# Kernel optimization log

Measured on AMD Instinct MI355X. Metric: run time of the kernel, lower is better.

The kernel has to match this reference:

```python
"""One inference step (2 trunk layers) of a hybrid chunk-causal streaming encoder.

Each layer: x += W_out [DiffAttn | mLSTM | ChunkMLP](RMSNorm(x) W_in);  x += PEER(RMSNorm(x)).
A final RMSNorm follows the stack. Two request groups share all weights:
  (i)  x_prompt (BATCH, SEQ, D_MODEL): first SEQ frames of new streams, no history.
  (ii) x_sample (DEC_BATCH, DEC_SEQ, D_MODEL): next frames of running streams with caches.

Cache / state inputs (leading DEPTH axis, then DEC_BATCH):
  cache_k          (DEPTH, DEC_BATCH, PAST_LEN, DA_HEADS, 2*DA_HEAD_DIM)  differential-attn keys [k1|k2]
  cache_v          (DEPTH, DEC_BATCH, PAST_LEN, DA_HEADS, DA_VDIM)
  state_mlstm_c    (DEPTH, DEC_BATCH, ML_HEADS, ML_HEAD_DIM, ML_HEAD_DIM)  C[key_dim, value_dim]
  state_mlstm_n    (DEPTH, DEC_BATCH, ML_HEADS, ML_HEAD_DIM)
  state_mlstm_m    (DEPTH, DEC_BATCH, ML_HEADS)                          running-max stabiliser
  state_mlstm_conv (DEPTH, DEC_BATCH, ML_CONV-1, ML_WIDTH)               last conv input rows

Returned tuple:
  y_prompt        (BATCH, SEQ, D_MODEL)
  y_sample        (DEC_BATCH, DEC_SEQ, D_MODEL)
  new_k_prompt    (DEPTH, BATCH, SEQ, DA_HEADS, 2*DA_HEAD_DIM)
  new_v_prompt    (DEPTH, BATCH, SEQ, DA_HEADS, DA_VDIM)
  new_c_prompt    (DEPTH, BATCH, ML_HEADS, ML_HEAD_DIM, ML_HEAD_DIM)
  new_n_prompt    (DEPTH, BATCH, ML_HEADS, ML_HEAD_DIM)
  new_m_prompt    (DEPTH, BATCH, ML_HEADS)
  new_conv_prompt (DEPTH, BATCH, ML_CONV-1, ML_WIDTH)
  new_k_sample    (DEPTH, DEC_BATCH, DEC_SEQ, DA_HEADS, 2*DA_HEAD_DIM)
  new_v_sample    (DEPTH, DEC_BATCH, DEC_SEQ, DA_HEADS, DA_VDIM)
  new_c_sample    (DEPTH, DEC_BATCH, ML_HEADS, ML_HEAD_DIM, ML_HEAD_DIM)
  new_n_sample    (DEPTH, DEC_BATCH, ML_HEADS, ML_HEAD_DIM)
  new_m_sample    (DEPTH, DEC_BATCH, ML_HEADS)
  new_conv_sample (DEPTH, DEC_BATCH, ML_CONV-1, ML_WIDTH)
  new_cmv_sample  (DEPTH, DEC_BATCH, DEC_SEQ, CM_WIDTH)   chunk-MLP v rows opening a new 128-chunk
"""
import math
import jax, jax.numpy as jnp
from jax import lax
import numpy as np

D_MODEL = 1024
BATCH = 4
SEQ = 4096
DEPTH = 2
DEC_BATCH = 8
DEC_SEQ = 64
PAST_LEN = 1024

CHUNK = 64
DA_HEADS = 4
DA_HEAD_DIM = 64
DA_VDIM = 2 * DA_HEAD_DIM
DA_WIDTH = DA_HEADS * DA_VDIM
ML_HEADS = 4
ML_HEAD_DIM = 64
ML_WIDTH = ML_HEADS * ML_HEAD_DIM
ML_CONV = 4
CM_GROUPS = 4
CM_WIDTH = 256
CM_GROUP_DIM = CM_WIDTH // CM_GROUPS
CM_CHUNK = 128
MIX_WIDTH = DA_WIDTH + ML_WIDTH + CM_WIDTH
SPLIT_SIZES = (DA_WIDTH, DA_WIDTH, DA_WIDTH, ML_WIDTH, ML_WIDTH, ML_WIDTH, ML_HEADS, ML_HEADS, CM_WIDTH, CM_WIDTH)
IN_WIDTH = sum(SPLIT_SIZES)
PEER_HEADS = 8
PEER_KEYS = 128
PEER_EXPERTS = PEER_KEYS * PEER_KEYS
PEER_QDIM = 256
PEER_HALF = PEER_QDIM // 2
PEER_TOPK = 16
PEER_BLOCK = 128
REL_BUCKETS = 32
REL_MAX_DIST = 128
QBLOCK = 128
EPS = 1e-6
NEG_INF = -1e30


def rmsnorm(x, g):
    xf = x.astype(jnp.float32)
    y = xf * lax.rsqrt(jnp.mean(xf * xf, axis=-1, keepdims=True) + EPS)
    return (y * g.astype(jnp.float32)).astype(x.dtype)


def split_proj(p):
    offs = [int(o) for o in np.cumsum(SPLIT_SIZES)[:-1]]
    return jnp.split(p, offs, axis=-1)


def rel_bucket(rel):
    half = REL_BUCKETS // 2
    max_exact = half // 2
    ret = jnp.where(rel > 0, half, 0)
    n = jnp.abs(rel)
    nf = jnp.maximum(n, 1).astype(jnp.float32)
    large = max_exact + (jnp.log(nf / max_exact) / math.log(REL_MAX_DIST / max_exact)
                         * (half - max_exact)).astype(jnp.int32)
    large = jnp.minimum(large, half - 1)
    return ret + jnp.where(n < max_exact, n, large)


def rel_bias(q_pos, k_pos, table):
    b = rel_bucket(k_pos[None, :] - q_pos[:, None])
    return jnp.transpose(table[b], (2, 0, 1)).astype(jnp.float32)


def diff_weights(q, k, bias, mask, lam):
    s = jnp.einsum('bqhcd,bkhcd->bhcqk', q, k).astype(jnp.float32) * (DA_HEAD_DIM ** -0.5)
    s = s + bias[None, :, None]
    if mask is not None:
        s = jnp.where(mask, s, NEG_INF)
    p = jax.nn.softmax(s, axis=-1)
    return p[:, :, 0] - lam * p[:, :, 1]


def diff_attention_prompt(q, k, v, rel_table, lam):
    B, S = q.shape[0], q.shape[1]
    nb = S // QBLOCK
    kk = k.reshape(B, S, DA_HEADS, 2, DA_HEAD_DIM)
    k_pos = jnp.arange(S)
    qb = jnp.moveaxis(q.reshape(B, nb, QBLOCK, DA_HEADS, 2, DA_HEAD_DIM), 1, 0)

    def block(args):
        qi, bi = args
        q_pos = bi * QBLOCK + jnp.arange(QBLOCK)
        mask = (k_pos[None, :] // CHUNK) <= (q_pos[:, None] // CHUNK)
        a = diff_weights(qi, kk, rel_bias(q_pos, k_pos, rel_table), mask, lam)
        return jnp.einsum('bhqk,bkhv->bqhv', a.astype(v.dtype), v)

    o = lax.map(block, (qb, jnp.arange(nb)))
    return jnp.moveaxis(o, 0, 1).reshape(B, S, DA_HEADS, DA_VDIM)


def diff_attention_step(q, k_all, v_all, rel_table, lam, past_len):
    B, L = q.shape[0], q.shape[1]
    K = k_all.shape[1]
    kk = k_all.reshape(B, K, DA_HEADS, 2, DA_HEAD_DIM)
    q_pos = past_len + jnp.arange(L)
    k_pos = jnp.arange(K)
    a = diff_weights(q, kk, rel_bias(q_pos, k_pos, rel_table), None, lam)
    return jnp.einsum('bhqk,bkhv->bqhv', a.astype(v_all.dtype), v_all)


def causal_conv(x, prev, w, b):
    L = x.shape[1]
    xp = jnp.concatenate([prev, x], axis=1)
    y = b
    for i in range(ML_CONV):
        y = y + xp[:, i:i + L] * w[i]
    return y, xp[:, xp.shape[1] - (ML_CONV - 1):]


def mlstm_chunk(state, inp):
    C, n, m = state
    q, k, v, ig, lf = inp
    L = q.shape[2]
    F = jnp.cumsum(lf, axis=-1)
    causal = jnp.tril(jnp.ones((L, L), dtype=bool))
    D = jnp.where(causal, F[..., :, None] - F[..., None, :] + ig[..., None, :], NEG_INF)
    inter = F + m[..., None]
    m_t = jnp.maximum(inter, jnp.max(D, axis=-1))
    Sw = jnp.einsum('bhtd,bhsd->bhts', q, k) * jnp.exp(D - m_t[..., None])
    iw = jnp.exp(inter - m_t)
    num = jnp.einsum('bhts,bhsv->bhtv', Sw, v) + iw[..., None] * jnp.einsum('bhtd,bhdv->bhtv', q, C)
    den = jnp.sum(Sw, axis=-1) + iw * jnp.einsum('bhtd,bhd->bht', q, n)
    h = num / jnp.maximum(jnp.abs(den), jnp.exp(-m_t))[..., None]
    FL = F[..., -1]
    tail = FL[..., None] - F + ig
    m_new = jnp.maximum(FL + m, jnp.max(tail, axis=-1))
    wc = jnp.exp(FL + m - m_new)
    ws = jnp.exp(tail - m_new[..., None])
    C_new = wc[..., None, None] * C + jnp.einsum('bhs,bhsd,bhsv->bhdv', ws, k, v)
    n_new = wc[..., None] * n + jnp.einsum('bhs,bhsd->bhd', ws, k)
    return (C_new, n_new, m_new), h


def peer(x2d, w_q, sub_keys, u_tab, v_tab):
    T = x2d.shape[0]
    Tp = ((T + PEER_BLOCK - 1) // PEER_BLOCK) * PEER_BLOCK
    xb = jnp.pad(x2d, ((0, Tp - T), (0, 0))).reshape(Tp // PEER_BLOCK, PEER_BLOCK, D_MODEL)
    keys = sub_keys.astype(jnp.float32)

    def block(xi):
        q = (xi @ w_q).astype(jnp.float32).reshape(PEER_BLOCK, PEER_HEADS, PEER_QDIM)
        q = q * lax.rsqrt(jnp.mean(q * q, axis=-1, keepdims=True) + EPS)
        q = q.reshape(PEER_BLOCK, PEER_HEADS, 2, PEER_HALF)
        s = jnp.einsum('thcd,hckd->thck', q, keys)
        v1, i1 = lax.top_k(s[:, :, 0], PEER_TOPK)
        v2, i2 = lax.top_k(s[:, :, 1], PEER_TOPK)
        cand = (v1[..., :, None] + v2[..., None, :]).reshape(PEER_BLOCK, PEER_HEADS, PEER_TOPK * PEER_TOPK)
        vs, ci = lax.top_k(cand, PEER_TOPK)
        e = (jnp.take_along_axis(i1, ci // PEER_TOPK, axis=-1) * PEER_KEYS
             + jnp.take_along_axis(i2, ci % PEER_TOPK, axis=-1))
        g = jax.nn.softmax(vs, axis=-1)
        act = jax.nn.gelu(jnp.einsum('thkd,td->thk', u_tab[e], xi).astype(jnp.float32), approximate=False)
        return jnp.einsum('thk,thkd->td', (g * act).astype(v_tab.dtype), v_tab[e])

    y = lax.map(block, xb).reshape(Tp, D_MODEL)
    return y[:T]


def layer(x, past, l, rel_table, norm1_g, w_in, da_lambda, da_subln_g, ml_conv_w, ml_conv_b,
          ml_wq, ml_wk, ml_gate_b, ml_norm_g, ml_skip, cm_norm_g, cm_ws, cm_b, w_out,
          norm2_g, peer_wq, peer_keys, peer_u, peer_v):
    B, L = x.shape[0], x.shape[1]
    f32 = jnp.float32
    lam_init = 0.8 - 0.6 * math.exp(-0.3 * l)
    xn = rmsnorm(x, norm1_g)
    qa, ka, va, mc, mv, mo, mi, mf, cu, cv = split_proj(xn @ w_in)

    q = qa.reshape(B, L, DA_HEADS, 2, DA_HEAD_DIM)
    k_rows = ka.reshape(B, L, DA_HEADS, 2 * DA_HEAD_DIM)
    v_rows = va.reshape(B, L, DA_HEADS, DA_VDIM)
    lp = da_lambda.astype(f32)
    lam = jnp.exp(jnp.sum(lp[0] * lp[1])) - jnp.exp(jnp.sum(lp[2] * lp[3])) + lam_init
    if past is None:
        o_da = diff_attention_prompt(q, k_rows, v_rows, rel_table, lam)
    else:
        past_k, past_v = past[0], past[1]
        k_all = jnp.concatenate([past_k, k_rows], axis=1)
        v_all = jnp.concatenate([past_v, v_rows], axis=1)
        o_da = diff_attention_step(q, k_all, v_all, rel_table, lam, past_k.shape[1])
    o_da = (rmsnorm(o_da, da_subln_g) * (1.0 - lam_init)).reshape(B, L, DA_WIDTH)

    prev = jnp.zeros((B, ML_CONV - 1, ML_WIDTH), x.dtype) if past is None else past[5]
    cc, conv_new = causal_conv(mc, prev, ml_conv_w, ml_conv_b)
    cc = jax.nn.silu(cc)
    cch = cc.reshape(B, L, ML_HEADS, ML_HEAD_DIM)
    qm = jnp.einsum('blhd,hde->bhle', cch, ml_wq).astype(f32)
    km = jnp.einsum('blhd,hde->bhle', cch, ml_wk).astype(f32) * (ML_HEAD_DIM ** -0.5)
    vm = jnp.transpose(mv.reshape(B, L, ML_HEADS, ML_HEAD_DIM), (0, 2, 1, 3)).astype(f32)
    ig = jnp.transpose((mi + ml_gate_b[0]).astype(f32), (0, 2, 1))
    lf = jax.nn.log_sigmoid(jnp.transpose((mf + ml_gate_b[1]).astype(f32), (0, 2, 1)))
    if past is None:
        nc = L // CHUNK
        state0 = (jnp.zeros((B, ML_HEADS, ML_HEAD_DIM, ML_HEAD_DIM), f32),
                  jnp.zeros((B, ML_HEADS, ML_HEAD_DIM), f32),
                  jnp.zeros((B, ML_HEADS), f32))

        def to_chunks(t):
            return jnp.moveaxis(t.reshape(t.shape[:2] + (nc, CHUNK) + t.shape[3:]), 2, 0)

        (C_new, n_new, m_new), hs = lax.scan(
            mlstm_chunk, state0,
            (to_chunks(qm), to_chunks(km), to_chunks(vm), to_chunks(ig), to_chunks(lf)))
        h = jnp.moveaxis(hs, 0, 2).reshape(B, ML_HEADS, L, ML_HEAD_DIM)
    else:
        (C_new, n_new, m_new), h = mlstm_chunk(
            (past[2].astype(f32), past[3].astype(f32), past[4].astype(f32)), (qm, km, vm, ig, lf))
    h = jnp.transpose(h, (0, 2, 1, 3))
    hn = rmsnorm(h, ml_norm_g.reshape(ML_HEADS, ML_HEAD_DIM)).reshape(B, L, ML_WIDTH).astype(x.dtype)
    o_ml = (hn + ml_skip * cc) * jax.nn.sigmoid(mo)

    u = jax.nn.gelu(cu, approximate=False)
    vcm = rmsnorm(jax.nn.gelu(cv, approximate=False), cm_norm_g)
    ws = cm_ws * jnp.tril(jnp.ones((CM_CHUNK, CM_CHUNK), cm_ws.dtype))
    vg = vcm.reshape(B, L, CM_GROUPS, CM_GROUP_DIM)
    if past is None:
        nchunk = L // CM_CHUNK
        vgc = vg.reshape(B, nchunk, CM_CHUNK, CM_GROUPS, CM_GROUP_DIM)
        mixed = jnp.einsum('gts,bnsgd->bntgd', ws, vgc) + cm_b.T[None, None, :, :, None]
        mixed = mixed.reshape(B, L, CM_WIDTH)
    else:
        mixed = jnp.einsum('gts,bsgd->btgd', ws[:, :L, :L], vg) + cm_b[:, :L].T[None, :, :, None]
        mixed = mixed.reshape(B, L, CM_WIDTH)
    o_cm = u * mixed

    x = x + jnp.concatenate([o_da, o_ml, o_cm], axis=-1) @ w_out
    xn2 = rmsnorm(x, norm2_g).reshape(B * L, D_MODEL)
    x = x + peer(xn2, peer_wq, peer_keys, peer_u, peer_v).reshape(B, L, D_MODEL)
    if past is None:
        return x, (k_rows, v_rows, C_new, n_new, m_new, conv_new)
    return x, (k_rows, v_rows, C_new, n_new, m_new, conv_new, vcm)


def setup_inputs(seed: int = 0) -> dict:
    key = jax.random.key(seed)
    ks = jax.random.split(key, 32)
    nrm = jax.random.normal
    f32 = jnp.float32
    fb = jnp.linspace(3.0, 6.0, ML_HEADS, dtype=f32)
    gate_b = jnp.stack([0.1 * nrm(ks[12], (DEPTH, ML_HEADS), f32),
                        fb[None, :] + 0.1 * nrm(ks[13], (DEPTH, ML_HEADS), f32)], axis=1)
    return {
        "x_prompt": nrm(ks[0], (BATCH, SEQ, D_MODEL), f32),
        "x_sample": nrm(ks[1], (DEC_BATCH, DEC_SEQ, D_MODEL), f32),
        "cache_k": nrm(ks[2], (DEPTH, DEC_BATCH, PAST_LEN, DA_HEADS, 2 * DA_HEAD_DIM), f32),
        "cache_v": nrm(ks[3], (DEPTH, DEC_BATCH, PAST_LEN, DA_HEADS, DA_VDIM), f32),
        "state_mlstm_c": 0.3 * nrm(ks[4], (DEPTH, DEC_BATCH, ML_HEADS, ML_HEAD_DIM, ML_HEAD_DIM), f32),
        "state_mlstm_n": 0.3 * nrm(ks[5], (DEPTH, DEC_BATCH, ML_HEADS, ML_HEAD_DIM), f32),
        "state_mlstm_m": 0.5 * nrm(ks[6], (DEPTH, DEC_BATCH, ML_HEADS), f32),
        "state_mlstm_conv": nrm(ks[7], (DEPTH, DEC_BATCH, ML_CONV - 1, ML_WIDTH), f32),
        "norm1_g": 1.0 + 0.1 * nrm(ks[8], (DEPTH, D_MODEL), f32),
        "w_in": nrm(ks[9], (DEPTH, D_MODEL, IN_WIDTH), f32) * D_MODEL ** -0.5,
        "da_lambda": 0.1 * nrm(ks[10], (DEPTH, 4, DA_HEAD_DIM), f32),
        "da_subln_g": 1.0 + 0.1 * nrm(ks[11], (DEPTH, DA_VDIM), f32),
        "rel_bias_table": 0.5 * nrm(ks[14], (REL_BUCKETS, DA_HEADS), f32),
        "ml_conv_w": nrm(ks[15], (DEPTH, ML_CONV, ML_WIDTH), f32) * ML_CONV ** -0.5,
        "ml_conv_b": 0.05 * nrm(ks[16], (DEPTH, ML_WIDTH), f32),
        "ml_wq": nrm(ks[17], (DEPTH, ML_HEADS, ML_HEAD_DIM, ML_HEAD_DIM), f32) * ML_HEAD_DIM ** -0.5,
        "ml_wk": nrm(ks[18], (DEPTH, ML_HEADS, ML_HEAD_DIM, ML_HEAD_DIM), f32) * ML_HEAD_DIM ** -0.5,
        "ml_gate_b": gate_b,
        "ml_norm_g": 1.0 + 0.1 * nrm(ks[19], (DEPTH, ML_WIDTH), f32),
        "ml_skip": 1.0 + 0.1 * nrm(ks[20], (DEPTH, ML_WIDTH), f32),
        "cm_norm_g": 1.0 + 0.1 * nrm(ks[21], (DEPTH, CM_WIDTH), f32),
        "cm_ws": nrm(ks[22], (DEPTH, CM_GROUPS, CM_CHUNK, CM_CHUNK), f32) * CM_CHUNK ** -0.5,
        "cm_b": 1.0 + 0.1 * nrm(ks[23], (DEPTH, CM_GROUPS, CM_CHUNK), f32),
        "w_out": nrm(ks[24], (DEPTH, MIX_WIDTH, D_MODEL), f32) * MIX_WIDTH ** -0.5,
        "norm2_g": 1.0 + 0.1 * nrm(ks[25], (DEPTH, D_MODEL), f32),
        "peer_wq": nrm(ks[26], (DEPTH, D_MODEL, PEER_HEADS * PEER_QDIM), f32) * D_MODEL ** -0.5,
        "peer_keys": nrm(ks[27], (DEPTH, PEER_HEADS, 2, PEER_KEYS, PEER_HALF), f32) * PEER_HALF ** -0.5,
        "peer_u": nrm(ks[28], (DEPTH, PEER_EXPERTS, D_MODEL), f32) * D_MODEL ** -0.5,
        "peer_v": 0.1 * nrm(ks[29], (DEPTH, PEER_EXPERTS, D_MODEL), f32),
        "final_g": 1.0 + 0.1 * nrm(ks[30], (D_MODEL,), f32),
    }


def reference(x_prompt, x_sample, cache_k, cache_v, state_mlstm_c, state_mlstm_n, state_mlstm_m,
              state_mlstm_conv, norm1_g, w_in, da_lambda, da_subln_g, rel_bias_table, ml_conv_w,
              ml_conv_b, ml_wq, ml_wk, ml_gate_b, ml_norm_g, ml_skip, cm_norm_g, cm_ws, cm_b,
              w_out, norm2_g, peer_wq, peer_keys, peer_u, peer_v, final_g):
    hp, hs = x_prompt, x_sample
    st_p, st_s = [], []
    for l in range(DEPTH):
        lw = (norm1_g[l], w_in[l], da_lambda[l], da_subln_g[l], ml_conv_w[l], ml_conv_b[l],
              ml_wq[l], ml_wk[l], ml_gate_b[l], ml_norm_g[l], ml_skip[l], cm_norm_g[l], cm_ws[l],
              cm_b[l], w_out[l], norm2_g[l], peer_wq[l], peer_keys[l], peer_u[l], peer_v[l])
        hp, sp = layer(hp, None, l, rel_bias_table, *lw)
        past = (cache_k[l], cache_v[l], state_mlstm_c[l], state_mlstm_n[l], state_mlstm_m[l],
                state_mlstm_conv[l])
        hs, ss = layer(hs, past, l, rel_bias_table, *lw)
        st_p.append(sp)
        st_s.append(ss)
    y_prompt = rmsnorm(hp, final_g)
    y_sample = rmsnorm(hs, final_g)
    new_k_prompt = jnp.stack([s[0] for s in st_p])
    new_v_prompt = jnp.stack([s[1] for s in st_p])
    new_c_prompt = jnp.stack([s[2] for s in st_p])
    new_n_prompt = jnp.stack([s[3] for s in st_p])
    new_m_prompt = jnp.stack([s[4] for s in st_p])
    new_conv_prompt = jnp.stack([s[5] for s in st_p])
    new_k_sample = jnp.stack([s[0] for s in st_s])
    new_v_sample = jnp.stack([s[1] for s in st_s])
    new_c_sample = jnp.stack([s[2] for s in st_s])
    new_n_sample = jnp.stack([s[3] for s in st_s])
    new_m_sample = jnp.stack([s[4] for s in st_s])
    new_conv_sample = jnp.stack([s[5] for s in st_s])
    new_cmv_sample = jnp.stack([s[6] for s in st_s])
    return (y_prompt, y_sample, new_k_prompt, new_v_prompt, new_c_prompt, new_n_prompt, new_m_prompt,
            new_conv_prompt, new_k_sample, new_v_sample, new_c_sample, new_n_sample, new_m_sample,
            new_conv_sample, new_cmv_sample)
```

## Files before the change

### kernel.hip

```cpp
#include <hip/hip_runtime.h>
#include <hip/hip_cooperative_groups.h>
#include <cstdio>
#include <cstdint>

namespace cg = cooperative_groups;

typedef unsigned short bf16_t;
typedef __attribute__((ext_vector_type(8))) __bf16 bf16x8;
typedef __attribute__((ext_vector_type(2))) __bf16 bf16x2;
typedef __attribute__((ext_vector_type(16))) float f32x16;
typedef __attribute__((ext_vector_type(2))) float f32x2;

#define D_MODEL 1024
#define NTOK 16896
#define NPROMPT 16384
#define SEQ 4096
#define NIN 2816
#define EPS 1e-6f
#define LOG2E 1.4426950408889634f
#define SKEYS 1088
#define NCU_UNITS 1056

constexpr size_t O_Y_P = 0;
constexpr size_t O_Y_S = O_Y_P + 16777216;
constexpr size_t O_K_P = O_Y_S + 524288;
constexpr size_t O_V_P = O_K_P + 16777216;
constexpr size_t O_C_P = O_V_P + 16777216;
constexpr size_t O_N_P = O_C_P + 131072;
constexpr size_t O_M_P = O_N_P + 2048;
constexpr size_t O_CONV_P = O_M_P + 32;
constexpr size_t O_K_S = O_CONV_P + 6144;
constexpr size_t O_V_S = O_K_S + 524288;
constexpr size_t O_C_S = O_V_S + 524288;
constexpr size_t O_N_S = O_C_S + 262144;
constexpr size_t O_M_S = O_N_S + 4096;
constexpr size_t O_CONV_S = O_M_S + 64;
constexpr size_t O_CMV_S = O_CONV_S + 12288;

constexpr size_t al256(size_t v) { return (v + 255) / 256 * 256; }
constexpr int SP_st_c = 0;
constexpr int SP_st_n = 262144;
constexpr int SP_st_m = 266240;
constexpr int SP_st_conv = 266304;
constexpr int SP_norm1_g = 278592;
constexpr int SP_da_subln_g = 280640;
constexpr int SP_ml_conv_w = 280896;
constexpr int SP_ml_conv_b = 282944;
constexpr int SP_ml_wq = 283456;
constexpr int SP_ml_wk = 316224;
constexpr int SP_ml_gate_b = 348992;
constexpr int SP_ml_norm_g = 349056;
constexpr int SP_ml_skip = 349568;
constexpr int SP_cm_norm_g = 350080;
constexpr int SP_cm_ws = 350592;
constexpr int SP_cm_b = 481664;
constexpr int SP_norm2_g = 482688;
constexpr int SP_final_g = 484736;
constexpr int SP_TOTAL = 485760;
constexpr size_t WS_bar = 0;
constexpr size_t WS_lam = al256(WS_bar + 16384);
constexpr size_t WS_lut = al256(WS_lam + (256));
constexpr size_t WS_sp = al256(WS_lut + (4*256*4));
constexpr size_t WS_wt_in = al256(WS_sp + (SP_TOTAL*4));
constexpr size_t WS_wg = al256(WS_wt_in + ((size_t)2*NIN*1024*2));
constexpr size_t WS_wt_out = al256(WS_wg + ((size_t)2*8*1024*4));
constexpr size_t WS_wt_pq = al256(WS_wt_out + ((size_t)2*1024*1024*2));
constexpr size_t WS_keysb = al256(WS_wt_pq + ((size_t)2*2048*1024*2));
constexpr size_t WS_ub8 = al256(WS_keysb + ((size_t)2*16*128*128*2));
constexpr size_t WS_vb8 = al256(WS_ub8 + ((size_t)2*16384*1024));
constexpr size_t WS_us = al256(WS_vb8 + ((size_t)2*16384*1024));
constexpr size_t WS_vs = al256(WS_us + ((size_t)2*16384*4));
constexpr size_t WS_Kbs = al256(WS_vs + ((size_t)2*16384*4));
constexpr size_t WS_Vts = al256(WS_Kbs + ((size_t)2*8*SKEYS*512*2));
constexpr size_t WS_x = al256(WS_Vts + ((size_t)2*8*4*128*SKEYS*2));
constexpr size_t WS_xn = al256(WS_x + ((size_t)NTOK*1024*4));
constexpr size_t WS_R0 = al256(WS_xn + ((size_t)NTOK*1024*2));
constexpr size_t WS_R0x = WS_R0;
constexpr size_t WS_Qb = al256(WS_R0x + (0));
constexpr size_t WS_Kb = al256(WS_Qb + ((size_t)NTOK*512*2));
constexpr size_t WS_Vt = al256(WS_Kb + ((size_t)NPROMPT*512*2));
constexpr size_t WS_P5 = al256(WS_Vt + ((size_t)16*128*SEQ*2));
constexpr size_t WS_ig = al256(WS_P5 + ((size_t)NTOK*1280*4));
constexpr size_t WS_lf = al256(WS_ig + ((size_t)NTOK*4*4));
constexpr size_t WS_Fc = al256(WS_lf + ((size_t)NTOK*4*4));
constexpr size_t WS_cc = al256(WS_Fc + ((size_t)NTOK*4*4));
constexpr size_t WS_qm = al256(WS_cc + ((size_t)NTOK*256*4));
constexpr size_t WS_km = al256(WS_qm + ((size_t)NTOK*256*4));
constexpr size_t WS_mst = al256(WS_km + ((size_t)NTOK*256*4));
constexpr size_t WS_mnx = al256(WS_mst + (NCU_UNITS*4));
constexpr size_t WS_wcs = al256(WS_mnx + (NCU_UNITS*4));
constexpr size_t WS_FLs = al256(WS_wcs + (NCU_UNITS*4));
constexpr size_t WS_U = al256(WS_FLs + (NCU_UNITS*4));
constexpr size_t WS_un = al256(WS_U + ((size_t)NCU_UNITS*4096*4));
constexpr size_t WS_Cst = al256(WS_un + ((size_t)NCU_UNITS*64*4));
constexpr size_t WS_nst = al256(WS_Cst + ((size_t)NCU_UNITS*4096*4));
constexpr size_t WS_END_MIXER = al256(WS_nst + ((size_t)NCU_UNITS*64*4));
constexpr size_t WS_qp = al256(WS_R0x + (0));
constexpr size_t WS_sc = al256(WS_qp + ((size_t)NTOK*2048*2));
constexpr size_t WS_eidx = al256(WS_sc + ((size_t)NTOK*2048*4));
constexpr size_t WS_egate = al256(WS_eidx + ((size_t)NTOK*128*4));
constexpr size_t WS_esu = al256(WS_egate + ((size_t)NTOK*128*4));
constexpr size_t WS_END_PEER = al256(WS_esu + ((size_t)NTOK*128*4));
constexpr size_t WS_NEED = WS_END_MIXER > WS_END_PEER ? WS_END_MIXER : WS_END_PEER;

struct Params {
  const float* in[30];
  float* out;
  char* ws;
  __device__ __forceinline__ const float* x_prompt() const { return in[0]; }
  __device__ __forceinline__ const float* x_sample() const { return in[1]; }
  __device__ __forceinline__ const float* cache_k() const { return in[2]; }
  __device__ __forceinline__ const float* cache_v() const { return in[3]; }
  __device__ __forceinline__ const float* w_in() const { return in[9]; }
  __device__ __forceinline__ const float* da_lambda() const { return in[10]; }
  __device__ __forceinline__ const float* rel_table() const { return in[12]; }
  __device__ __forceinline__ const float* w_out() const { return in[23]; }
  __device__ __forceinline__ const float* peer_wq() const { return in[25]; }
  __device__ __forceinline__ const float* peer_keys() const { return in[26]; }
  __device__ __forceinline__ const float* peer_u() const { return in[27]; }
  __device__ __forceinline__ const float* peer_v() const { return in[28]; }
  __device__ __forceinline__ const float* st_c() const { return reinterpret_cast<const float*>(ws + WS_sp) + SP_st_c; }
  __device__ __forceinline__ const float* st_n() const { return reinterpret_cast<const float*>(ws + WS_sp) + SP_st_n; }
  __device__ __forceinline__ const float* st_m() const { return reinterpret_cast<const float*>(ws + WS_sp) + SP_st_m; }
  __device__ __forceinline__ const float* st_conv() const { return reinterpret_cast<const float*>(ws + WS_sp) + SP_st_conv; }
  __device__ __forceinline__ const float* norm1_g() const { return reinterpret_cast<const float*>(ws + WS_sp) + SP_norm1_g; }
  __device__ __forceinline__ const float* da_subln_g() const { return reinterpret_cast<const float*>(ws + WS_sp) + SP_da_subln_g; }
  __device__ __forceinline__ const float* ml_conv_w() const { return reinterpret_cast<const float*>(ws + WS_sp) + SP_ml_conv_w; }
  __device__ __forceinline__ const float* ml_conv_b() const { return reinterpret_cast<const float*>(ws + WS_sp) + SP_ml_conv_b; }
  __device__ __forceinline__ const float* ml_wq() const { return reinterpret_cast<const float*>(ws + WS_sp) + SP_ml_wq; }
  __device__ __forceinline__ const float* ml_wk() const { return reinterpret_cast<const float*>(ws + WS_sp) + SP_ml_wk; }
  __device__ __forceinline__ const float* ml_gate_b() const { return reinterpret_cast<const float*>(ws + WS_sp) + SP_ml_gate_b; }
  __device__ __forceinline__ const float* ml_norm_g() const { return reinterpret_cast<const float*>(ws + WS_sp) + SP_ml_norm_g; }
  __device__ __forceinline__ const float* ml_skip() const { return reinterpret_cast<const float*>(ws + WS_sp) + SP_ml_skip; }
  __device__ __forceinline__ const float* cm_norm_g() const { return reinterpret_cast<const float*>(ws + WS_sp) + SP_cm_norm_g; }
  __device__ __forceinline__ const float* cm_ws() const { return reinterpret_cast<const float*>(ws + WS_sp) + SP_cm_ws; }
  __device__ __forceinline__ const float* cm_b() const { return reinterpret_cast<const float*>(ws + WS_sp) + SP_cm_b; }
  __device__ __forceinline__ const float* norm2_g() const { return reinterpret_cast<const float*>(ws + WS_sp) + SP_norm2_g; }
  __device__ __forceinline__ const float* final_g() const { return reinterpret_cast<const float*>(ws + WS_sp) + SP_final_g; }
  __device__ __forceinline__ float* lam() const { return reinterpret_cast<float*>(ws + WS_lam); }
  __device__ __forceinline__ float* lut() const { return reinterpret_cast<float*>(ws + WS_lut); }
  __device__ __forceinline__ float* sp() const { return reinterpret_cast<float*>(ws + WS_sp); }
  __device__ __forceinline__ bf16_t* wt_in() const { return reinterpret_cast<bf16_t*>(ws + WS_wt_in); }
  __device__ __forceinline__ float* wg() const { return reinterpret_cast<float*>(ws + WS_wg); }
  __device__ __forceinline__ bf16_t* wt_out() const { return reinterpret_cast<bf16_t*>(ws + WS_wt_out); }
  __device__ __forceinline__ bf16_t* wt_pq() const { return reinterpret_cast<bf16_t*>(ws + WS_wt_pq); }
  __device__ __forceinline__ bf16_t* keysb() const { return reinterpret_cast<bf16_t*>(ws + WS_keysb); }
  __device__ __forceinline__ unsigned char* ub8() const { return reinterpret_cast<unsigned char*>(ws + WS_ub8); }
  __device__ __forceinline__ unsigned char* vb8() const { return reinterpret_cast<unsigned char*>(ws + WS_vb8); }
  __device__ __forceinline__ float* us() const { return reinterpret_cast<float*>(ws + WS_us); }
  __device__ __forceinline__ float* vs() const { return reinterpret_cast<float*>(ws + WS_vs); }
  __device__ __forceinline__ bf16_t* Kbs() const { return reinterpret_cast<bf16_t*>(ws + WS_Kbs); }
  __device__ __forceinline__ bf16_t* Vts() const { return reinterpret_cast<bf16_t*>(ws + WS_Vts); }
  __device__ __forceinline__ float* x() const { return reinterpret_cast<float*>(ws + WS_x); }
  __device__ __forceinline__ bf16_t* xn() const { return reinterpret_cast<bf16_t*>(ws + WS_xn); }
  __device__ __forceinline__ bf16_t* Qb() const { return reinterpret_cast<bf16_t*>(ws + WS_Qb); }
  __device__ __forceinline__ bf16_t* Kb() const { return reinterpret_cast<bf16_t*>(ws + WS_Kb); }
  __device__ __forceinline__ bf16_t* Vt() const { return reinterpret_cast<bf16_t*>(ws + WS_Vt); }
  __device__ __forceinline__ float* P5() const { return reinterpret_cast<float*>(ws + WS_P5); }
  __device__ __forceinline__ float* ig() const { return reinterpret_cast<float*>(ws + WS_ig); }
  __device__ __forceinline__ float* lf() const { return reinterpret_cast<float*>(ws + WS_lf); }
  __device__ __forceinline__ float* Fc() const { return reinterpret_cast<float*>(ws + WS_Fc); }
  __device__ __forceinline__ float* cc() const { return reinterpret_cast<float*>(ws + WS_cc); }
  __device__ __forceinline__ float* qm() const { return reinterpret_cast<float*>(ws + WS_qm); }
  __device__ __forceinline__ float* km() const { return reinterpret_cast<float*>(ws + WS_km); }
  __device__ __forceinline__ float* mst() const { return reinterpret_cast<float*>(ws + WS_mst); }
  __device__ __forceinline__ float* mnx() const { return reinterpret_cast<float*>(ws + WS_mnx); }
  __device__ __forceinline__ float* wcs() const { return reinterpret_cast<float*>(ws + WS_wcs); }
  __device__ __forceinline__ float* FLs() const { return reinterpret_cast<float*>(ws + WS_FLs); }
  __device__ __forceinline__ float* U() const { return reinterpret_cast<float*>(ws + WS_U); }
  __device__ __forceinline__ float* un() const { return reinterpret_cast<float*>(ws + WS_un); }
  __device__ __forceinline__ float* Cst() const { return reinterpret_cast<float*>(ws + WS_Cst); }
  __device__ __forceinline__ float* nst() const { return reinterpret_cast<float*>(ws + WS_nst); }
  __device__ __forceinline__ bf16_t* qp() const { return reinterpret_cast<bf16_t*>(ws + WS_qp); }
  __device__ __forceinline__ float* sc() const { return reinterpret_cast<float*>(ws + WS_sc); }
  __device__ __forceinline__ int* eidx() const { return reinterpret_cast<int*>(ws + WS_eidx); }
  __device__ __forceinline__ float* egate() const { return reinterpret_cast<float*>(ws + WS_egate); }
  __device__ __forceinline__ float* esu() const { return reinterpret_cast<float*>(ws + WS_esu); }
};

__device__ __forceinline__ unsigned pack2(float a, float b) {
  f32x2 v = {a, b};
  bf16x2 r = __builtin_convertvector(v, bf16x2);
  return *reinterpret_cast<unsigned*>(&r);
}
__device__ __forceinline__ bf16_t f2bf(float a) { return (bf16_t)(pack2(a, 0.f) & 0xFFFFu); }
__device__ __forceinline__ float bf_lo(unsigned u) { return __uint_as_float(u << 16); }
__device__ __forceinline__ float bf_hi(unsigned u) { return __uint_as_float(u & 0xFFFF0000u); }
__device__ __forceinline__ float gelu_exact(float x) { return 0.5f * x * (1.f + erff(x * 0.70710678118654752f)); }
__device__ __forceinline__ float sigmoidf_(float x) { return 1.f / (1.f + __expf(-x)); }
template <int CTRL>
__device__ __forceinline__ float dpp_f(float v) {
  return __builtin_bit_cast(float, __builtin_amdgcn_update_dpp(0, __builtin_bit_cast(int, v), CTRL, 0xf, 0xf, true));
}
__device__ __forceinline__ float swap16_sum(float x) {
  auto s = __builtin_amdgcn_permlane16_swap(__float_as_uint(x), __float_as_uint(x), false, false);
  return __uint_as_float(s[0]) + __uint_as_float(s[1]);
}
__device__ __forceinline__ float swap32_sum(float x) {
  auto s = __builtin_amdgcn_permlane32_swap(__float_as_uint(x), __float_as_uint(x), false, false);
  return __uint_as_float(s[0]) + __uint_as_float(s[1]);
}
__device__ __forceinline__ float swap16_max(float x) {
  auto s = __builtin_amdgcn_permlane16_swap(__float_as_uint(x), __float_as_uint(x), false, false);
  return fmaxf(__uint_as_float(s[0]), __uint_as_float(s[1]));
}
__device__ __forceinline__ float swap32_max(float x) {
  auto s = __builtin_amdgcn_permlane32_swap(__float_as_uint(x), __float_as_uint(x), false, false);
  return fmaxf(__uint_as_float(s[0]), __uint_as_float(s[1]));
}
__device__ __forceinline__ float row16_sum(float v) {
  v += dpp_f<0xB1>(v); v += dpp_f<0x4E>(v); v += dpp_f<0x141>(v); v += dpp_f<0x140>(v);
  return v;
}
__device__ __forceinline__ float row16_max(float v) {
  v = fmaxf(v, dpp_f<0xB1>(v)); v = fmaxf(v, dpp_f<0x4E>(v)); v = fmaxf(v, dpp_f<0x141>(v)); v = fmaxf(v, dpp_f<0x140>(v));
  return v;
}
__device__ __forceinline__ float wave_sum(float v) { return swap32_sum(swap16_sum(row16_sum(v))); }
__device__ __forceinline__ float wave_max(float v) { return swap32_max(swap16_max(row16_max(v))); }
__device__ __forceinline__ const float* xrow_in(const Params& p, int l, int t) {
  if (l == 0) return (t < NPROMPT) ? p.x_prompt() + (size_t)t * D_MODEL : p.x_sample() + (size_t)(t - NPROMPT) * D_MODEL;
  return p.x() + (size_t)t * D_MODEL;
}
__device__ __forceinline__ bf16x8 as_bf16x8(uint4 v) { return *reinterpret_cast<bf16x8*>(&v); }

__device__ __forceinline__ int tid_opaque() { int t = threadIdx.x; asm volatile("" : "+v"(t)); return t; }
__device__ __forceinline__ int sgpr_opaque(int v) { asm volatile("" : "+s"(v)); return v; }
__device__ __forceinline__ int bid_opaque(int v) { asm volatile("" : "+s"(v)); __builtin_assume(v >= 0); __builtin_assume(v < 1024); return v; }
__device__ __forceinline__ int nblk_opaque(int v) { asm volatile("" : "+s"(v)); __builtin_assume(v >= 1); __builtin_assume(v <= 1024); return v; }
#define SMEM_BYTES 73728

__device__ __forceinline__ void transpose_tile(const float* __restrict__ src, int lds, bf16_t* __restrict__ dst, int K, int n0, int k0,
                               int gate_skip, float* tile  ) {
  const int tid = tid_opaque();
  const int c = tid & 63, r0 = tid >> 6;
  int n = n0 + c;
  int col = n + ((gate_skip && n >= 2304) ? 8 : 0);
#pragma unroll 4
  for (int j = 0; j < 16; ++j) {
    int r = r0 + 4 * j;
    tile[r * 65 + c] = src[(size_t)(k0 + r) * lds + col];
  }
  __syncthreads();
  const int nn = tid >> 2, kg = (tid & 3) * 16;
  unsigned w[8];
#pragma unroll
  for (int j = 0; j < 8; ++j) w[j] = pack2(tile[(kg + 2 * j) * 65 + nn], tile[(kg + 2 * j + 1) * 65 + nn]);
  uint4* d = reinterpret_cast<uint4*>(dst + (size_t)(n0 + nn) * K + k0 + kg);
  d[0] = make_uint4(w[0], w[1], w[2], w[3]);
  d[1] = make_uint4(w[4], w[5], w[6], w[7]);
  __syncthreads();
}

__device__ __forceinline__ int rel_bucket_dev(int rel) {
  int ret = rel > 0 ? 16 : 0;
  int n = rel < 0 ? -rel : rel;
  int b;
  if (n < 8) b = n;
  else if (n < 12) b = 8;
  else if (n < 16) b = 9;
  else if (n < 23) b = 10;
  else if (n < 32) b = 11;
  else if (n < 46) b = 12;
  else if (n < 64) b = 13;
  else if (n < 91) b = 14;
  else b = 15;
  return ret + b;
}

__device__ __forceinline__ void ph_prep(const Params& p, char* smem, int bid, int nblk) {
  const int tid = tid_opaque();
  float* tile = reinterpret_cast<float*>(smem);
  for (int u = bid; u < 2 * 1472; u += nblk) {
    int l = u / 1472, r = u % 1472;
    if (r < 704) {
      int nt = r / 16, kt = r % 16;
      transpose_tile(p.w_in() + (size_t)l * 1024 * 2824, 2824, p.wt_in() + (size_t)l * NIN * 1024, 1024, nt * 64, kt * 64, 1, tile);
    } else if (r < 960) {
      r -= 704; int nt = r / 16, kt = r % 16;
      transpose_tile(p.w_out() + (size_t)l * 1024 * 1024, 1024, p.wt_out() + (size_t)l * 1024 * 1024, 1024, nt * 64, kt * 64, 0, tile);
    } else {
      r -= 960; int nt = r / 16, kt = r % 16;
      transpose_tile(p.peer_wq() + (size_t)l * 1024 * 2048, 2048, p.wt_pq() + (size_t)l * 2048 * 1024, 1024, nt * 64, kt * 64, 0, tile);
    }
  }
  for (int u = bid; u < 1024; u += nblk) {
    int kt = u & 15, h = (u >> 4) & 3, b = (u >> 6) & 7, l = u >> 9;
    const float* src = p.cache_v() + (((size_t)(l * 8 + b) * 1024 + kt * 64) * 4 + h) * 128;
    {
      int c = tid & 127, r0 = tid >> 7;
      for (int j = 0; j < 32; ++j) { int r = r0 + 2 * j; tile[r * 129 + c] = src[(size_t)r * 512 + c]; }
    }
    __syncthreads();
    {
      int dv = tid >> 1, half = tid & 1;
      bf16_t* dst = p.Vts() + ((size_t)((l * 8 + b) * 4 + h) * 128 + dv) * SKEYS + kt * 64 + half * 32;
      unsigned w[16];
#pragma unroll
      for (int j = 0; j < 16; ++j) {
        int pos0 = half * 32 + 2 * j;
        int blk = (pos0 >> 2) & 3;
        int oblk = (blk == 1) ? 2 : (blk == 2 ? 1 : blk);
        int key0 = (pos0 & ~15) + oblk * 4 + (pos0 & 3);
        w[j] = pack2(tile[key0 * 129 + dv], tile[(key0 + 1) * 129 + dv]);
      }
      uint4* d4 = reinterpret_cast<uint4*>(dst);
      d4[0] = make_uint4(w[0], w[1], w[2], w[3]);
      d4[1] = make_uint4(w[4], w[5], w[6], w[7]);
      d4[2] = make_uint4(w[8], w[9], w[10], w[11]);
      d4[3] = make_uint4(w[12], w[13], w[14], w[15]);
    }
    __syncthreads();
  }
  const size_t gtid = (size_t)bid * 256 + tid, gsz = (size_t)nblk * 256;
  {
    const int lane = tid & 63, wv = tid >> 6;
    for (int r = bid * 4 + wv; r < 2 * 32768; r += nblk * 4) {
      const int tab = r >> 15, row = r & 32767;
      const float* src = (tab == 0 ? p.peer_u() : p.peer_v()) + (size_t)row * 1024 + lane * 16;
      float4 f0 = reinterpret_cast<const float4*>(src)[0], f1 = reinterpret_cast<const float4*>(src)[1];
      float4 f2 = reinterpret_cast<const float4*>(src)[2], f3 = reinterpret_cast<const float4*>(src)[3];
      float am = fmaxf(fmaxf(fmaxf(fabsf(f0.x), fabsf(f0.y)), fmaxf(fabsf(f0.z), fabsf(f0.w))),
                       fmaxf(fmaxf(fabsf(f1.x), fabsf(f1.y)), fmaxf(fabsf(f1.z), fabsf(f1.w))));
      am = fmaxf(am, fmaxf(fmaxf(fmaxf(fabsf(f2.x), fabsf(f2.y)), fmaxf(fabsf(f2.z), fabsf(f2.w))),
                           fmaxf(fmaxf(fabsf(f3.x), fabsf(f3.y)), fmaxf(fabsf(f3.z), fabsf(f3.w)))));
      am = wave_max(am);
      const float sc = am > 0.f ? 224.f / am : 1.f;
      int w0 = 0, w1 = 0, w2 = 0, w3 = 0;
      w0 = __builtin_amdgcn_cvt_pk_fp8_f32(f0.x * sc, f0.y * sc, w0, false); w0 = __builtin_amdgcn_cvt_pk_fp8_f32(f0.z * sc, f0.w * sc, w0, true);
      w1 = __builtin_amdgcn_cvt_pk_fp8_f32(f1.x * sc, f1.y * sc, w1, false); w1 = __builtin_amdgcn_cvt_pk_fp8_f32(f1.z * sc, f1.w * sc, w1, true);
      w2 = __builtin_amdgcn_cvt_pk_fp8_f32(f2.x * sc, f2.y * sc, w2, false); w2 = __builtin_amdgcn_cvt_pk_fp8_f32(f2.z * sc, f2.w * sc, w2, true);
      w3 = __builtin_amdgcn_cvt_pk_fp8_f32(f3.x * sc, f3.y * sc, w3, false); w3 = __builtin_amdgcn_cvt_pk_fp8_f32(f3.z * sc, f3.w * sc, w3, true);
      unsigned char* dst = (tab == 0 ? p.ub8() : p.vb8()) + (size_t)row * 1024 + lane * 16;
      *reinterpret_cast<uint4*>(dst) = make_uint4((unsigned)w0, (unsigned)w1, (unsigned)w2, (unsigned)w3);
      if (lane == 0) (tab == 0 ? p.us() : p.vs())[row] = am > 0.f ? am * (1.f / 224.f) : 1.f;
    }
  }
  {
    const size_t n8 = (size_t)2 * 16 * 128 * 128 / 8;
    for (size_t i = gtid; i < n8; i += gsz) {
      float4 a = reinterpret_cast<const float4*>(p.peer_keys())[2 * i], b = reinterpret_cast<const float4*>(p.peer_keys())[2 * i + 1];
      reinterpret_cast<uint4*>(p.keysb())[i] = make_uint4(pack2(a.x, a.y), pack2(a.z, a.w), pack2(b.x, b.y), pack2(b.z, b.w));
    }
  }
  {
    const size_t n8 = (size_t)2 * 8 * 1024 * 512 / 8;
    for (size_t i = gtid; i < n8; i += gsz) {
      size_t e = i * 8;
      size_t lb = e / (1024 * 512), rem = e % (1024 * 512);
      float4 a = reinterpret_cast<const float4*>(p.cache_k())[2 * i], b = reinterpret_cast<const float4*>(p.cache_k())[2 * i + 1];
      *reinterpret_cast<uint4*>(p.Kbs() + lb * (SKEYS * 512) + rem) = make_uint4(pack2(a.x, a.y), pack2(a.z, a.w), pack2(b.x, b.y), pack2(b.z, b.w));
    }
  }
  for (size_t i = gtid; i < 2 * 8 * 1024; i += gsz) {
    int l = (int)(i / 8192), r = (int)(i % 8192), g = r / 1024, k = r % 1024;
    p.wg()[i] = p.w_in()[((size_t)l * 1024 + k) * 2824 + 2304 + g];
  }
  {
    float* sp = reinterpret_cast<float*>(p.ws + WS_sp);
    for (size_t i = gtid; i < 262144; i += gsz) sp[SP_st_c + i] = p.in[4][i];
    for (size_t i = gtid; i < 4096; i += gsz) sp[SP_st_n + i] = p.in[5][i];
    for (size_t i = gtid; i < 64; i += gsz) sp[SP_st_m + i] = p.in[6][i];
    for (size_t i = gtid; i < 12288; i += gsz) sp[SP_st_conv + i] = p.in[7][i];
    for (size_t i = gtid; i < 2048; i += gsz) sp[SP_norm1_g + i] = p.in[8][i];
    for (size_t i = gtid; i < 256; i += gsz) sp[SP_da_subln_g + i] = p.in[11][i];
    for (size_t i = gtid; i < 2048; i += gsz) sp[SP_ml_conv_w + i] = p.in[13][i];
    for (size_t i = gtid; i < 512; i += gsz) sp[SP_ml_conv_b + i] = p.in[14][i];
    for (size_t i = gtid; i < 32768; i += gsz) sp[SP_ml_wq + i] = p.in[15][i];
    for (size_t i = gtid; i < 32768; i += gsz) sp[SP_ml_wk + i] = p.in[16][i];
    for (size_t i = gtid; i < 16; i += gsz) sp[SP_ml_gate_b + i] = p.in[17][i];
    for (size_t i = gtid; i < 512; i += gsz) sp[SP_ml_norm_g + i] = p.in[18][i];
    for (size_t i = gtid; i < 512; i += gsz) sp[SP_ml_skip + i] = p.in[19][i];
    for (size_t i = gtid; i < 512; i += gsz) sp[SP_cm_norm_g + i] = p.in[20][i];
    for (size_t i = gtid; i < 131072; i += gsz) sp[SP_cm_ws + i] = p.in[21][i];
    for (size_t i = gtid; i < 1024; i += gsz) sp[SP_cm_b + i] = p.in[22][i];
    for (size_t i = gtid; i < 2048; i += gsz) sp[SP_norm2_g + i] = p.in[24][i];
    for (size_t i = gtid; i < 1024; i += gsz) sp[SP_final_g + i] = p.in[29][i];
  }
  if (bid == 0) {
    for (int i = tid; i < 4 * 256; i += 256) {
      int h = i >> 8, j = i & 255;
      int rel = j - 191; if (rel > 63) rel = 63;
      p.lut()[i] = p.rel_table()[rel_bucket_dev(rel) * 4 + h] * LOG2E;
    }
    if (tid < 2) {
      const float* lp = p.da_lambda() + tid * 256;
      float s01 = 0.f, s23 = 0.f;
      for (int d = 0; d < 64; ++d) { s01 += lp[d] * lp[64 + d]; s23 += lp[128 + d] * lp[192 + d]; }
      float lam_init = 0.8f - 0.6f * expf(-0.3f * (float)tid);
      p.lam()[tid] = expf(s01) - expf(s23) + lam_init;
    }
  }
}

template <int MODE>
__device__ __forceinline__ void ph_rmsnorm(const Params& p, int l, int bid, int nblk) {
  const int lane = tid_opaque() & 63, w = tid_opaque() >> 6;
  const float* g = (MODE == 0) ? p.norm1_g() + l * 1024 : (MODE == 1 ? p.norm2_g() + l * 1024 : p.final_g());
  float4 gv[4];
#pragma unroll
  for (int j = 0; j < 4; ++j) gv[j] = reinterpret_cast<const float4*>(g)[lane + 64 * j];
  for (int t = bid * 4 + w; t < NTOK; t += nblk * 4) {
    const float* xr = (MODE == 0) ? xrow_in(p, l, t) : p.x() + (size_t)t * 1024;
    float4 xv[4];
    float ss = 0.f;
#pragma unroll
    for (int j = 0; j < 4; ++j) {
      xv[j] = reinterpret_cast<const float4*>(xr)[lane + 64 * j];
      ss += xv[j].x * xv[j].x + xv[j].y * xv[j].y + xv[j].z * xv[j].z + xv[j].w * xv[j].w;
    }
    ss = wave_sum(ss);
    float r = rsqrtf(ss * (1.f / 1024.f) + EPS);
#pragma unroll
    for (int j = 0; j < 4; ++j) {
      xv[j].x *= r * gv[j].x; xv[j].y *= r * gv[j].y; xv[j].z *= r * gv[j].z; xv[j].w *= r * gv[j].w;
    }
    if (MODE == 2) {
      float* o = (t < NPROMPT) ? p.out + O_Y_P + (size_t)t * 1024 : p.out + O_Y_S + (size_t)(t - NPROMPT) * 1024;
#pragma unroll
      for (int j = 0; j < 4; ++j) reinterpret_cast<float4*>(o)[lane + 64 * j] = xv[j];
    } else {
      uint2* o = reinterpret_cast<uint2*>(p.xn() + (size_t)t * 1024);
#pragma unroll
      for (int j = 0; j < 4; ++j) o[lane + 64 * j] = make_uint2(pack2(xv[j].x, xv[j].y), pack2(xv[j].z, xv[j].w));
    }
    if (MODE == 0) {
      float pre[8];
#pragma unroll
      for (int i = 0; i < 8; ++i) {
        const float4* wr = reinterpret_cast<const float4*>(p.wg() + ((size_t)l * 8 + i) * 1024);
        float s = 0.f;
#pragma unroll
        for (int j = 0; j < 4; ++j) {
          float4 wv = wr[lane + 64 * j];
          s += xv[j].x * wv.x + xv[j].y * wv.y + xv[j].z * wv.z + xv[j].w * wv.w;
        }
        pre[i] = wave_sum(s);
      }
      if (lane < 4) {
        float a = pre[0]; a = lane == 1 ? pre[1] : a; a = lane == 2 ? pre[2] : a; a = lane == 3 ? pre[3] : a;
        float f = pre[4]; f = lane == 1 ? pre[5] : f; f = lane == 2 ? pre[6] : f; f = lane == 3 ? pre[7] : f;
        p.ig()[(size_t)t * 4 + lane] = a + p.ml_gate_b()[l * 8 + lane];
        float z = f + p.ml_gate_b()[l * 8 + 4 + lane];
        p.lf()[(size_t)t * 4 + lane] = fminf(z, 0.f) - log1pf(expf(-fabsf(z)));
      }
    }
  }
}

enum { EPI_WIN = 0, EPI_WOUT = 1, EPI_PQ = 2, EPI_SC = 3 };

template <int EPI>
__device__ __forceinline__ void gemm_store(const Params& p, int l, int t, int n, float v) {
  if (EPI == EPI_WOUT) {
    const float* xi = xrow_in(p, l, t);
    p.x()[(size_t)t * 1024 + n] = xi[n] + v;
  } else if (EPI == EPI_PQ) {
    p.qp()[(size_t)t * 2048 + n] = f2bf(v);
  } else if (EPI == EPI_SC) {
    p.sc()[(size_t)t * 2048 + n] = v;
  }
}

template <int EPI>
__device__ __forceinline__ void ph_gemm(const Params& p, int l, char* smem, int bid, int nblk) {
  constexpr int NT = (EPI == EPI_WIN) ? 22 : (EPI == EPI_WOUT ? 8 : 16);
  constexpr int MT = NTOK / 128;
  constexpr int K = (EPI == EPI_SC) ? 128 : 1024;
  constexpr int NK = K / 64;
  const bf16_t* A; int lda; const bf16_t* Bt; int ldb;
  if (EPI == EPI_WIN) { A = p.xn(); lda = 1024; Bt = p.wt_in() + (size_t)l * NIN * 1024; ldb = 1024; }
  else if (EPI == EPI_WOUT) { A = p.xn(); lda = 1024; Bt = p.wt_out() + (size_t)l * 1024 * 1024; ldb = 1024; }
  else if (EPI == EPI_PQ) { A = p.xn(); lda = 1024; Bt = p.wt_pq() + (size_t)l * 2048 * 1024; ldb = 1024; }
  else { A = p.qp(); lda = 2048; Bt = p.keysb() + (size_t)l * 16 * 128 * 128; ldb = 128; }

  const int tid = tid_opaque(), lane = tid & 63, w = tid >> 6;
  const int wm = w >> 1, wn = w & 1, lr = lane & 31, lh = lane >> 5;
  char* sA = smem;
  char* sB = smem + 32768;
  const int ld_c = tid & 7, ld_r = tid >> 3;

  for (int tile = bid; tile < MT * NT; tile += nblk) {
    const int mt = tile / NT, nt = tile % NT;
    const bf16_t* Ag = A + (size_t)(mt * 128) * lda + ((EPI == EPI_SC) ? nt * 128 : 0);
    const bf16_t* Bg = Bt + (size_t)(nt * 128) * ldb;
    uint4 ra[4], rb[4];
    f32x16 acc[2][2];
#pragma unroll
    for (int i = 0; i < 2; ++i)
#pragma unroll
      for (int j = 0; j < 2; ++j)
#pragma unroll
        for (int r = 0; r < 16; ++r) acc[i][j][r] = 0.f;

#pragma unroll
    for (int j = 0; j < 4; ++j) {
      ra[j] = *reinterpret_cast<const uint4*>(Ag + (size_t)(ld_r + 32 * j) * lda + ld_c * 8);
      rb[j] = *reinterpret_cast<const uint4*>(Bg + (size_t)(ld_r + 32 * j) * ldb + ld_c * 8);
    }
#pragma unroll
    for (int j = 0; j < 4; ++j) {
      int row = ld_r + 32 * j; int pc = ld_c ^ ((row >> 1) & 7);
      *reinterpret_cast<uint4*>(sA + row * 128 + pc * 16) = ra[j];
      *reinterpret_cast<uint4*>(sB + row * 128 + pc * 16) = rb[j];
    }
    __syncthreads();
    for (int kt = 0; kt < NK; ++kt) {
      const int buf = kt & 1;
      if (kt + 1 < NK) {
#pragma unroll
        for (int j = 0; j < 4; ++j) {
          ra[j] = *reinterpret_cast<const uint4*>(Ag + (size_t)(ld_r + 32 * j) * lda + (kt + 1) * 64 + ld_c * 8);
          rb[j] = *reinterpret_cast<const uint4*>(Bg + (size_t)(ld_r + 32 * j) * ldb + (kt + 1) * 64 + ld_c * 8);
        }
      }
      const char* cA = sA + buf * 16384;
      const char* cB = sB + buf * 16384;
#pragma unroll
      for (int ks = 0; ks < 4; ++ks) {
        bf16x8 af[2], bfr[2];
#pragma unroll
        for (int i = 0; i < 2; ++i) {
          int row = wm * 64 + i * 32 + lr; int pc = (ks * 2 + lh) ^ ((row >> 1) & 7);
          af[i] = as_bf16x8(*reinterpret_cast<const uint4*>(cA + row * 128 + pc * 16));
        }
#pragma unroll
        for (int j = 0; j < 2; ++j) {
          int row = wn * 64 + j * 32 + lr; int pc = (ks * 2 + lh) ^ ((row >> 1) & 7);
          bfr[j] = as_bf16x8(*reinterpret_cast<const uint4*>(cB + row * 128 + pc * 16));
        }
#pragma unroll
        for (int i = 0; i < 2; ++i)
#pragma unroll
          for (int j = 0; j < 2; ++j)
            acc[i][j] = __builtin_amdgcn_mfma_f32_32x32x16_bf16(af[i], bfr[j], acc[i][j], 0, 0, 0);
      }
      if (kt + 1 < NK) {
        char* nA = sA + (buf ^ 1) * 16384;
        char* nB = sB + (buf ^ 1) * 16384;
#pragma unroll
        for (int j = 0; j < 4; ++j) {
          int row = ld_r + 32 * j; int pc = ld_c ^ ((row >> 1) & 7);
          *reinterpret_cast<uint4*>(nA + row * 128 + pc * 16) = ra[j];
          *reinterpret_cast<uint4*>(nB + row * 128 + pc * 16) = rb[j];
        }
      }
      __syncthreads();
    }
    if (EPI != EPI_WIN) {
#pragma unroll
      for (int i = 0; i < 2; ++i)
#pragma unroll
        for (int j = 0; j < 2; ++j)
#pragma unroll
          for (int r = 0; r < 16; ++r) {
            int t = mt * 128 + wm * 64 + i * 32 + (r & 3) + 8 * (r >> 2) + 4 * lh;
            int n = nt * 128 + wn * 64 + j * 32 + lr;
            gemm_store<EPI>(p, l, t, n, acc[i][j][r]);
          }
    } else {
      const int seg = nt >> 2;
#pragma unroll
      for (int i = 0; i < 2; ++i)
#pragma unroll
        for (int j = 0; j < 2; ++j) {
          const int n = nt * 128 + wn * 64 + j * 32 + lr;
          if (nt < 4) {
#pragma unroll
            for (int r = 0; r < 16; ++r) {
              int t = mt * 128 + wm * 64 + i * 32 + (r & 3) + 8 * (r >> 2) + 4 * lh;
              p.Qb()[(size_t)t * 512 + n] = f2bf(acc[i][j][r] * (0.125f * LOG2E));
            }
          } else if (nt < 8) {
            const int n2 = n - 512;
#pragma unroll
            for (int r = 0; r < 16; ++r) {
              int t = mt * 128 + wm * 64 + i * 32 + (r & 3) + 8 * (r >> 2) + 4 * lh;
              float v = acc[i][j][r];
              if (t < NPROMPT) {
                p.out[O_K_P + (size_t)l * (4 * 4096 * 512) + (size_t)t * 512 + n2] = v;
                p.Kb()[(size_t)t * 512 + n2] = f2bf(v);
              } else {
                int ts = t - NPROMPT, b = ts >> 6, ii = ts & 63;
                p.out[O_K_S + (size_t)l * (8 * 64 * 512) + (size_t)ts * 512 + n2] = v;
                p.Kbs()[((size_t)(l * 8 + b) * SKEYS + 1024 + ii) * 512 + n2] = f2bf(v);
              }
            }
          } else if (nt < 12) {
            const int n2 = n - 1024, h = n2 >> 7, dv = n2 & 127;
#pragma unroll
            for (int rg = 0; rg < 4; ++rg) {
              int tb = mt * 128 + wm * 64 + i * 32 + 8 * rg + 4 * lh;
              float v0 = acc[i][j][rg * 4 + 0], v1 = acc[i][j][rg * 4 + 1], v2 = acc[i][j][rg * 4 + 2], v3 = acc[i][j][rg * 4 + 3];
              uint2 pk = make_uint2(pack2(v0, v1), pack2(v2, v3));
              int posblk = 2 * lh + (rg & 1);
              if (tb < NPROMPT) {
                float* o = p.out + O_V_P + (size_t)l * (4 * 4096 * 512) + (size_t)tb * 512 + n2;
                o[0] = v0; o[512] = v1; o[1024] = v2; o[1536] = v3;
                int b = tb >> 12, s = tb & 4095;
                int pos = (s & ~15) + posblk * 4;
                *reinterpret_cast<uint2*>(p.Vt() + ((size_t)(b * 4 + h) * 128 + dv) * SEQ + pos) = pk;
              } else {
                int ts = tb - NPROMPT, b = ts >> 6, ii = ts & 63;
                float* o = p.out + O_V_S + (size_t)l * (8 * 64 * 512) + (size_t)ts * 512 + n2;
                o[0] = v0; o[512] = v1; o[1024] = v2; o[1536] = v3;
                int pos = 1024 + (ii & ~15) + posblk * 4;
                *reinterpret_cast<uint2*>(p.Vts() + ((size_t)((l * 8 + b) * 4 + h) * 128 + dv) * SKEYS + pos) = pk;
              }
            }
          } else {
            const int n2 = n - 1536;
            const bool act = (n >= 2304);
#pragma unroll
            for (int r = 0; r < 16; ++r) {
              int t = mt * 128 + wm * 64 + i * 32 + (r & 3) + 8 * (r >> 2) + 4 * lh;
              float v = acc[i][j][r];
              if (act) v = gelu_exact(v);
              p.P5()[(size_t)t * 1280 + n2] = v;
            }
          }
        }
      (void)seg;
    }
  }
}

__device__ __forceinline__ void ph_attn(const Params& p, int l, char* smem, int bid, int nblk) {
  const int tid = tid_opaque(), lane = tid & 63, w = tid >> 6;
  const int c = w >> 1, qhalf = w & 1, lr = lane & 31, lh = lane >> 5;
  char* sK = smem;
  char* sV = smem + 16384;
  float* sLut = reinterpret_cast<float*>(smem + 32768);
  char* sQ = smem + 33792 + w * 4096;
  float* sO2 = reinterpret_cast<float*>(smem);
  const float lam = p.lam()[l];
  const float lam_init = 0.8f - 0.6f * expf(-0.3f * (float)l);

  for (int uu = bid; uu < 1056; uu += nblk) {
    int b, h, qc, S, qrow0; const bf16_t *Kbase, *Vbase;
    bool samp = false; int u2 = uu;
    if (uu >= 752 && uu < 784) samp = true; else if (uu >= 784) u2 = uu - 32;
    if (!samp) {
      qc = 63 - (u2 >> 4); int bh = u2 & 15; b = bh >> 2; h = bh & 3; S = SEQ;
      Kbase = p.Kb() + (size_t)b * SEQ * 512 + h * 128;
      Vbase = p.Vt() + (size_t)(b * 4 + h) * 128 * SEQ;
      qrow0 = b * SEQ + qc * 64;
    } else {
      int us = uu - 752; b = us >> 2; h = us & 3; qc = 16; S = SKEYS;
      Kbase = p.Kbs() + (size_t)(l * 8 + b) * SKEYS * 512 + h * 128;
      Vbase = p.Vts() + (size_t)((l * 8 + b) * 4 + h) * 128 * SKEYS;
      qrow0 = NPROMPT + b * 64;
    }
    const int ntiles = qc + 1;
    __syncthreads();
    sLut[tid] = p.lut()[h * 256 + tid];
    {
      const int qc8 = lane & 7, qr = lane >> 3;
#pragma unroll
      for (int j = 0; j < 4; ++j) {
        int row = qr + 8 * j;
        uint4 v = *reinterpret_cast<const uint4*>(p.Qb() + (size_t)(qrow0 + qhalf * 32 + row) * 512 + h * 128 + c * 64 + qc8 * 8);
        *reinterpret_cast<uint4*>(sQ + row * 128 + ((qc8 ^ ((row >> 1) & 7)) * 16)) = v;
      }
    }
    f32x16 o[4];
#pragma unroll
    for (int d = 0; d < 4; ++d)
#pragma unroll
      for (int r = 0; r < 16; ++r) o[d][r] = 0.f;
    float m_run = -1e30f, l_run = 0.f;
    const float c15 = p.lut()[h * 256];

    uint4 rk0, rk1, rk2, rk3, rv0, rv1, rv2, rv3;
    const int kc = tid & 15, kr = tid >> 4;
    const int vc = tid & 7, vr = tid >> 3;
    const char* Kt = reinterpret_cast<const char*>(Kbase);
    const char* Vb = reinterpret_cast<const char*>(Vbase);
    const unsigned koff = (unsigned)kr * 1024u + (unsigned)kc * 16u;
    const unsigned voff = (unsigned)vr * (unsigned)(S * 2) + (unsigned)vc * 16u;
    const size_t vjs = (size_t)S * 64;
#define ATTN_GL1(KT, J, RK, RV)                                                                              \
  RK = *reinterpret_cast<const uint4*>(Kt + ((size_t)((KT) * 64 + 16 * (J)) * 1024) + koff);                 \
  RV = *reinterpret_cast<const uint4*>(Vb + ((size_t)(J) * vjs + (size_t)(KT) * 128) + voff);
#define ATTN_GLOAD(KT) ATTN_GL1(KT, 0, rk0, rv0) ATTN_GL1(KT, 1, rk1, rv1) ATTN_GL1(KT, 2, rk2, rv2) ATTN_GL1(KT, 3, rk3, rv3)
#define ATTN_SW1(J, RK, RV)                                                                                  \
  {                                                                                                          \
    int row = kr + 16 * (J); int pc = (kc & 7) ^ ((row >> 1) & 7);                                           \
    *reinterpret_cast<uint4*>(sK + (kc >> 3) * 8192 + row * 128 + pc * 16) = RK;                             \
    int row2 = vr + 32 * (J); int pc2 = vc ^ ((row2 >> 1) & 7);                                              \
    *reinterpret_cast<uint4*>(sV + row2 * 128 + pc2 * 16) = RV;                                              \
  }
    ATTN_GLOAD(0)
    for (int kt = 0; kt < ntiles; ++kt) {
      __syncthreads();
      ATTN_SW1(0, rk0, rv0) ATTN_SW1(1, rk1, rv1) ATTN_SW1(2, rk2, rv2) ATTN_SW1(3, rk3, rv3)
      __syncthreads();
      if (kt + 1 < ntiles) { ATTN_GLOAD(kt + 1) }
      f32x16 s[2];
#pragma unroll
      for (int kb = 0; kb < 2; ++kb) {
#pragma unroll
        for (int r = 0; r < 16; ++r) s[kb][r] = 0.f;
#pragma unroll
        for (int ks = 0; ks < 4; ++ks) {
          int row = kb * 32 + lr; int pc = (ks * 2 + lh) ^ ((row >> 1) & 7);
          bf16x8 kf = as_bf16x8(*reinterpret_cast<const uint4*>(sK + c * 8192 + row * 128 + pc * 16));
          bf16x8 qf = as_bf16x8(*reinterpret_cast<const uint4*>(sQ + lr * 128 + (((ks * 2 + lh) ^ ((lr >> 1) & 7)) * 16)));
          s[kb] = __builtin_amdgcn_mfma_f32_32x32x16_bf16(kf, qf, s[kb], 0, 0, 0);
        }
      }
      if (kt >= qc - 2) {
        const int base = (kt - qc) * 64 - (qhalf * 32 + lr) + 191 + 4 * lh;
#pragma unroll
        for (int kb = 0; kb < 2; ++kb)
#pragma unroll
          for (int r = 0; r < 16; ++r) s[kb][r] += sLut[base + kb * 32 + (r & 3) + 8 * (r >> 2)];
      } else {
#pragma unroll
        for (int kb = 0; kb < 2; ++kb)
#pragma unroll
          for (int r = 0; r < 16; ++r) s[kb][r] += c15;
      }
      float mx = s[0][0];
#pragma unroll
      for (int kb = 0; kb < 2; ++kb)
#pragma unroll
        for (int r = 0; r < 16; ++r) mx = fmaxf(mx, s[kb][r]);
      mx = swap32_max(mx);
      const float m_new = fmaxf(m_run, mx);
      const float alpha = __builtin_amdgcn_exp2f(m_run - m_new);
      m_run = m_new;
      float ps = 0.f;
#pragma unroll
      for (int kb = 0; kb < 2; ++kb)
#pragma unroll
        for (int r = 0; r < 16; ++r) { float pv = __builtin_amdgcn_exp2f(s[kb][r] - m_new); s[kb][r] = pv; ps += pv; }
      l_run = l_run * alpha + ps;
#pragma unroll
      for (int d = 0; d < 4; ++d)
#pragma unroll
        for (int r = 0; r < 16; ++r) o[d][r] *= alpha;
#pragma unroll
      for (int ks2 = 0; ks2 < 4; ++ks2) {
        const int kb = ks2 >> 1, sh = (ks2 & 1) * 8;
        uint4 pw = make_uint4(pack2(s[kb][sh + 0], s[kb][sh + 1]), pack2(s[kb][sh + 2], s[kb][sh + 3]),
                              pack2(s[kb][sh + 4], s[kb][sh + 5]), pack2(s[kb][sh + 6], s[kb][sh + 7]));
        bf16x8 pf = as_bf16x8(pw);
#pragma unroll
        for (int d = 0; d < 4; ++d) {
          int row = d * 32 + lr; int pc = (ks2 * 2 + lh) ^ ((row >> 1) & 7);
          bf16x8 vf = as_bf16x8(*reinterpret_cast<const uint4*>(sV + row * 128 + pc * 16));
          o[d] = __builtin_amdgcn_mfma_f32_32x32x16_bf16(vf, pf, o[d], 0, 0, 0);
        }
        __builtin_amdgcn_sched_barrier(0);
      }
    }
    float lt = swap32_sum(l_run);
    float inv = 1.f / lt;
    __syncthreads();
    if (c == 1) {
#pragma unroll
      for (int d = 0; d < 4; ++d)
#pragma unroll
        for (int r = 0; r < 16; ++r) sO2[(qhalf * 64 + d * 16 + r) * 64 + lane] = o[d][r] * inv;
    }
    __syncthreads();
    if (c == 0) {
      float ss = 0.f;
#pragma unroll
      for (int d = 0; d < 4; ++d)
#pragma unroll
        for (int r = 0; r < 16; ++r) {
          float v = o[d][r] * inv - lam * sO2[(qhalf * 64 + d * 16 + r) * 64 + lane];
          o[d][r] = v; ss += v * v;
        }
      ss = swap32_sum(ss);
      const float rn = rsqrtf(ss * (1.f / 128.f) + EPS) * (1.f - lam_init);
      const float* gs = p.da_subln_g() + l * 128;
      bf16_t* orow = p.xn() + (size_t)(qrow0 + qhalf * 32 + lr) * 1024 + h * 128;
#pragma unroll
      for (int d = 0; d < 4; ++d)
#pragma unroll
        for (int rg = 0; rg < 4; ++rg) {
          int dv = d * 32 + 8 * rg + 4 * lh;
          float4 g4 = *reinterpret_cast<const float4*>(gs + dv);
          uint2 pk = make_uint2(pack2(o[d][rg * 4 + 0] * rn * g4.x, o[d][rg * 4 + 1] * rn * g4.y),
                                pack2(o[d][rg * 4 + 2] * rn * g4.z, o[d][rg * 4 + 3] * rn * g4.w));
          *reinterpret_cast<uint2*>(orow + dv) = pk;
        }
    }
  }
}

__device__ __forceinline__ void ph_mlconv(const Params& p, int l, char* smem, int bid, int nblk) {
  const int tid = tid_opaque();
  float* s_mc = reinterpret_cast<float*>(smem);
  float* s_cc = s_mc + 67 * 64;
  float* s_wq = s_cc + 64 * 65;
  float* s_wk = s_wq + 4096;
  for (int u = bid; u < 264 * 4; u += nblk) {
    const int ci = u >> 2, h = u & 3;
    int token0, bq; bool samp = ci >= 256;
    if (!samp) token0 = ci * 64; else token0 = NPROMPT + (ci - 256) * 64;
    bq = samp ? (ci - 256) : (ci >> 6);
    const int cidx = samp ? 0 : (ci & 63);
    __syncthreads();
    for (int i = tid; i < 67 * 64; i += 256) {
      int r = i >> 6, d = i & 63;
      float v;
      if (r >= 3) v = p.P5()[(size_t)(token0 + r - 3) * 1280 + h * 64 + d];
      else if (samp) v = p.st_conv()[((size_t)(l * 8 + bq) * 3 + r) * 256 + h * 64 + d];
      else if (cidx == 0) v = 0.f;
      else v = p.P5()[(size_t)(token0 + r - 3) * 1280 + h * 64 + d];
      s_mc[i] = v;
    }
    for (int i = tid; i < 4096; i += 256) {
      s_wq[i] = p.ml_wq()[(size_t)(l * 4 + h) * 4096 + i];
      s_wk[i] = p.ml_wk()[(size_t)(l * 4 + h) * 4096 + i];
    }
    __syncthreads();
    {
      const int d = tid & 63, t0 = tid >> 6;
      const int ch = h * 64 + d;
      const float w0 = p.ml_conv_w()[(l * 4 + 0) * 256 + ch], w1 = p.ml_conv_w()[(l * 4 + 1) * 256 + ch];
      const float w2 = p.ml_conv_w()[(l * 4 + 2) * 256 + ch], w3 = p.ml_conv_w()[(l * 4 + 3) * 256 + ch];
      const float bb = p.ml_conv_b()[l * 256 + ch];
      for (int t = t0; t < 64; t += 4) {
        float y = bb + w0 * s_mc[t * 64 + d] + w1 * s_mc[(t + 1) * 64 + d] + w2 * s_mc[(t + 2) * 64 + d] + w3 * s_mc[(t + 3) * 64 + d];
        y = y * sigmoidf_(y);
        s_cc[t * 65 + d] = y;
        p.cc()[(size_t)(token0 + t) * 256 + ch] = y;
      }
      if (samp || cidx == 63) {
        if (tid < 192) {
          int r = tid >> 6;
          float v = s_mc[(64 + r) * 64 + d];
          if (samp) p.out[O_CONV_S + ((size_t)(l * 8 + bq) * 3 + r) * 256 + ch] = v;
          else p.out[O_CONV_P + ((size_t)(l * 4 + bq) * 3 + r) * 256 + ch] = v;
        }
      }
    }
    __syncthreads();
    {
      const int ty = tid >> 4, tx = tid & 15;
      float aq[4][4], ak[4][4];
#pragma unroll
      for (int i = 0; i < 4; ++i)
#pragma unroll
        for (int j = 0; j < 4; ++j) { aq[i][j] = 0.f; ak[i][j] = 0.f; }
      for (int d = 0; d < 64; ++d) {
        float4 wq4 = *reinterpret_cast<const float4*>(s_wq + d * 64 + tx * 4);
        float4 wk4 = *reinterpret_cast<const float4*>(s_wk + d * 64 + tx * 4);
#pragma unroll
        for (int i = 0; i < 4; ++i) {
          float a = s_cc[(ty * 4 + i) * 65 + d];
          aq[i][0] += a * wq4.x; aq[i][1] += a * wq4.y; aq[i][2] += a * wq4.z; aq[i][3] += a * wq4.w;
          ak[i][0] += a * wk4.x; ak[i][1] += a * wk4.y; ak[i][2] += a * wk4.z; ak[i][3] += a * wk4.w;
        }
      }
#pragma unroll
      for (int i = 0; i < 4; ++i) {
        size_t o = (size_t)(token0 + ty * 4 + i) * 256 + h * 64 + tx * 4;
        *reinterpret_cast<float4*>(p.qm() + o) = make_float4(aq[i][0], aq[i][1], aq[i][2], aq[i][3]);
        *reinterpret_cast<float4*>(p.km() + o) = make_float4(ak[i][0] * 0.125f, ak[i][1] * 0.125f, ak[i][2] * 0.125f, ak[i][3] * 0.125f);
      }
    }
  }
}

__device__ __forceinline__ void ph_mchain(const Params& p, int l, int bid, int nblk) {
  const int lane = tid_opaque() & 63, w = tid_opaque() >> 6;
  for (int u = bid * 4 + w; u < 48; u += nblk * 4) {
    const bool samp = u >= 16;
    int b, h, nch, token0, cu0; float m;
    if (!samp) { b = u >> 2; h = u & 3; nch = 64; token0 = b * SEQ; cu0 = (b * 4 + h) * 64; m = 0.f; }
    else { int us = u - 16; b = us >> 2; h = us & 3; nch = 1; token0 = NPROMPT + b * 64; cu0 = 1024 + us; m = p.st_m()[(l * 8 + b) * 4 + h]; }
    for (int c = 0; c < nch; ++c) {
      const int t = token0 + c * 64 + lane;
      float lfv = p.lf()[(size_t)t * 4 + h], igv = p.ig()[(size_t)t * 4 + h];
      float F = lfv;
#pragma unroll
      for (int d = 1; d < 64; d <<= 1) { float n = __shfl_up(F, d); if (lane >= d) F += n; }
      const float FL = __shfl(F, 63);
      const float tail = FL - F + igv;
      const float mx = wave_max(tail);
      const float mn = fmaxf(FL + m, mx);
      p.Fc()[(size_t)t * 4 + h] = F;
      if (lane == 0) {
        p.mst()[cu0 + c] = m; p.mnx()[cu0 + c] = mn; p.wcs()[cu0 + c] = expf(FL + m - mn); p.FLs()[cu0 + c] = FL;
      }
      m = mn;
    }
    if (lane == 0) {
      if (!samp) p.out[O_M_P + (l * 4 + b) * 4 + h] = m;
      else p.out[O_M_S + (l * 8 + b) * 4 + h] = m;
    }
  }
}

__device__ __forceinline__ void cu_decode(int cu, int& token0, int& h) {
  if (cu < 1024) { int bh = cu >> 6, c = cu & 63; token0 = (bh >> 2) * SEQ + c * 64; h = bh & 3; }
  else { int us = cu - 1024; token0 = NPROMPT + (us >> 2) * 64; h = us & 3; }
}

__device__ __forceinline__ void ph_mlU(const Params& p, int l, char* smem, int bid, int nblk) {
  const int tid = tid_opaque();
  float* s_k = reinterpret_cast<float*>(smem);
  float* s_v = s_k + 4096;
  for (int cu = bid; cu < NCU_UNITS; cu += nblk) {
    int token0, h; cu_decode(cu, token0, h);
    const float FL = p.FLs()[cu], mn = p.mnx()[cu];
    __syncthreads();
    for (int i = tid; i < 1024; i += 256) {
      int s = i >> 4, d4 = (i & 15) * 4;
      const int t = token0 + s;
      float wsv = expf(FL - p.Fc()[(size_t)t * 4 + h] + p.ig()[(size_t)t * 4 + h] - mn);
      float4 k4 = *reinterpret_cast<const float4*>(p.km() + (size_t)t * 256 + h * 64 + d4);
      float4 v4 = *reinterpret_cast<const float4*>(p.P5() + (size_t)t * 1280 + 256 + h * 64 + d4);
      *reinterpret_cast<float4*>(s_k + s * 64 + d4) = make_float4(k4.x * wsv, k4.y * wsv, k4.z * wsv, k4.w * wsv);
      *reinterpret_cast<float4*>(s_v + s * 64 + d4) = v4;
    }
    __syncthreads();
    const int ty = tid >> 4, tx = tid & 15;
    float a[4][4];
#pragma unroll
    for (int i = 0; i < 4; ++i)
#pragma unroll
      for (int j = 0; j < 4; ++j) a[i][j] = 0.f;
    for (int s = 0; s < 64; ++s) {
      float4 k4 = *reinterpret_cast<const float4*>(s_k + s * 64 + ty * 4);
      float4 v4 = *reinterpret_cast<const float4*>(s_v + s * 64 + tx * 4);
      float kk[4] = {k4.x, k4.y, k4.z, k4.w};
#pragma unroll
      for (int i = 0; i < 4; ++i) { a[i][0] += kk[i] * v4.x; a[i][1] += kk[i] * v4.y; a[i][2] += kk[i] * v4.z; a[i][3] += kk[i] * v4.w; }
    }
#pragma unroll
    for (int i = 0; i < 4; ++i)
      *reinterpret_cast<float4*>(p.U() + (size_t)cu * 4096 + (ty * 4 + i) * 64 + tx * 4) = make_float4(a[i][0], a[i][1], a[i][2], a[i][3]);
    if (tid < 64) {
      float s0 = 0.f;
      for (int s = 0; s < 64; ++s) s0 += s_k[s * 64 + tid];
      p.un()[(size_t)cu * 64 + tid] = s0;
    }
  }
}

__device__ __forceinline__ void ph_mlscan(const Params& p, int l, int bid, int nblk) {
  const size_t gtid = (size_t)bid * 256 + tid_opaque(), gsz = (size_t)nblk * 256;
  const size_t NPC = 16 * 4096, NSC = 32 * 4096, NPN = 16 * 64, NSN = 32 * 64;
  for (size_t i = gtid; i < NPC + NSC + NPN + NSN; i += gsz) {
    if (i < NPC) {
      int bh = (int)(i >> 12), e = (int)(i & 4095);
      float C = 0.f;
      for (int c = 0; c < 64; ++c) {
        int cu = bh * 64 + c;
        p.Cst()[(size_t)cu * 4096 + e] = C;
        C = p.wcs()[cu] * C + p.U()[(size_t)cu * 4096 + e];
      }
      p.out[O_C_P + (size_t)l * (16 * 4096) + i] = C;
    } else if (i < NPC + NSC) {
      size_t j = i - NPC; int us = (int)(j >> 12), e = (int)(j & 4095); int cu = 1024 + us;
      float C = p.st_c()[(size_t)l * (32 * 4096) + j];
      p.Cst()[(size_t)cu * 4096 + e] = C;
      p.out[O_C_S + (size_t)l * (32 * 4096) + j] = p.wcs()[cu] * C + p.U()[(size_t)cu * 4096 + e];
    } else if (i < NPC + NSC + NPN) {
      size_t j = i - NPC - NSC; int bh = (int)(j >> 6), d = (int)(j & 63);
      float n = 0.f;
      for (int c = 0; c < 64; ++c) {
        int cu = bh * 64 + c;
        p.nst()[(size_t)cu * 64 + d] = n;
        n = p.wcs()[cu] * n + p.un()[(size_t)cu * 64 + d];
      }
      p.out[O_N_P + (size_t)l * (16 * 64) + j] = n;
    } else {
      size_t j = i - NPC - NSC - NPN; int us = (int)(j >> 6), d = (int)(j & 63); int cu = 1024 + us;
      float n = p.st_n()[(size_t)l * (32 * 64) + j];
      p.nst()[(size_t)cu * 64 + d] = n;
      p.out[O_N_S + (size_t)l * (32 * 64) + j] = p.wcs()[cu] * n + p.un()[(size_t)cu * 64 + d];
    }
  }
}

__device__ __forceinline__ void ph_mlout(const Params& p, int l, char* smem, int bid, int nblk) {
  const int tid = tid_opaque();
  float* s_q = reinterpret_cast<float*>(smem);
  float* s_k = s_q + 64 * 65;
  float* s_v = s_k + 64 * 65;
  float* s_C = s_v + 4096;
  float* s_F = s_C + 4096;
  float* s_a = s_F + 64;
  float* s_mt = s_a + 64;
  float* s_iw = s_mt + 64;
  float* s_n = s_iw + 64;
  float* s_den = s_n + 64;
  for (int cu = bid; cu < NCU_UNITS; cu += nblk) {
    int token0, h; cu_decode(cu, token0, h);
    const float m0 = p.mst()[cu];
    __syncthreads();
    for (int i = tid; i < 1024; i += 256) {
      int s = i >> 4, d4 = (i & 15) * 4;
      const int t = token0 + s;
      float4 q4 = *reinterpret_cast<const float4*>(p.qm() + (size_t)t * 256 + h * 64 + d4);
      float4 k4 = *reinterpret_cast<const float4*>(p.km() + (size_t)t * 256 + h * 64 + d4);
      float4 v4 = *reinterpret_cast<const float4*>(p.P5() + (size_t)t * 1280 + 256 + h * 64 + d4);
      float4 c4 = *reinterpret_cast<const float4*>(p.Cst() + (size_t)cu * 4096 + s * 64 + d4);
      s_q[s * 65 + d4] = q4.x; s_q[s * 65 + d4 + 1] = q4.y; s_q[s * 65 + d4 + 2] = q4.z; s_q[s * 65 + d4 + 3] = q4.w;
      s_k[s * 65 + d4] = k4.x; s_k[s * 65 + d4 + 1] = k4.y; s_k[s * 65 + d4 + 2] = k4.z; s_k[s * 65 + d4 + 3] = k4.w;
      *reinterpret_cast<float4*>(s_v + s * 64 + d4) = v4;
      *reinterpret_cast<float4*>(s_C + s * 64 + d4) = c4;
    }
    if (tid < 64) {
      const int t = token0 + tid;
      float F = p.Fc()[(size_t)t * 4 + h], g = p.ig()[(size_t)t * 4 + h];
      s_F[tid] = F; s_a[tid] = g - F;
      s_n[tid] = p.nst()[(size_t)cu * 64 + tid];
    }
    __syncthreads();
    if (tid < 64) {
      float pm = -1e30f;
      for (int s = 0; s <= tid; ++s) pm = fmaxf(pm, s_a[s]);
      float F = s_F[tid];
      float mt = F + fmaxf(m0, pm);
      s_mt[tid] = mt;
      s_iw[tid] = expf(F + m0 - mt);
    }
    __syncthreads();
    const int ty = tid >> 4, tx = tid & 15;
    float acc[4][4];
#pragma unroll
    for (int i = 0; i < 4; ++i)
#pragma unroll
      for (int j = 0; j < 4; ++j) acc[i][j] = 0.f;
    for (int d = 0; d < 64; ++d) {
      float qv[4], kv[4];
#pragma unroll
      for (int i = 0; i < 4; ++i) { qv[i] = s_q[(ty * 4 + i) * 65 + d]; kv[i] = s_k[(tx * 4 + i) * 65 + d]; }
#pragma unroll
      for (int i = 0; i < 4; ++i)
#pragma unroll
        for (int j = 0; j < 4; ++j) acc[i][j] += qv[i] * kv[j];
    }
    __syncthreads();
#pragma unroll
    for (int i = 0; i < 4; ++i) {
      const int t = ty * 4 + i;
      const float Ft = s_F[t], mt = s_mt[t];
#pragma unroll
      for (int j = 0; j < 4; ++j) {
        const int s = tx * 4 + j;
        float v = (s <= t) ? acc[i][j] * expf(Ft + s_a[s] - mt) : 0.f;
        s_k[t * 65 + s] = v;
      }
    }
    __syncthreads();
    if (tid < 64) {
      float den = 0.f, qn = 0.f;
      for (int s = 0; s < 64; ++s) { den += s_k[tid * 65 + s]; qn += s_q[tid * 65 + s] * s_n[s]; }
      s_den[tid] = den + s_iw[tid] * qn;
    }
    float num[4][4], qc[4][4];
#pragma unroll
    for (int i = 0; i < 4; ++i)
#pragma unroll
      for (int j = 0; j < 4; ++j) { num[i][j] = 0.f; qc[i][j] = 0.f; }
    for (int s = 0; s < 64; ++s) {
      float4 v4 = *reinterpret_cast<const float4*>(s_v + s * 64 + tx * 4);
      float4 c4 = *reinterpret_cast<const float4*>(s_C + s * 64 + tx * 4);
#pragma unroll
      for (int i = 0; i < 4; ++i) {
        float sw = s_k[(ty * 4 + i) * 65 + s], qq = s_q[(ty * 4 + i) * 65 + s];
        num[i][0] += sw * v4.x; num[i][1] += sw * v4.y; num[i][2] += sw * v4.z; num[i][3] += sw * v4.w;
        qc[i][0] += qq * c4.x; qc[i][1] += qq * c4.y; qc[i][2] += qq * c4.z; qc[i][3] += qq * c4.w;
      }
    }
    __syncthreads();
#pragma unroll
    for (int i = 0; i < 4; ++i) {
      const int t = ty * 4 + i;
      const float iw = s_iw[t];
      const float dn = fmaxf(fabsf(s_den[t]), expf(-s_mt[t]));
      float hv[4]; float ss = 0.f;
#pragma unroll
      for (int j = 0; j < 4; ++j) { hv[j] = (num[i][j] + iw * qc[i][j]) / dn; ss += hv[j] * hv[j]; }
      ss = row16_sum(ss);
      const float rn = rsqrtf(ss * (1.f / 64.f) + EPS);
      const int ch = h * 64 + tx * 4;
      const size_t tg = (size_t)(token0 + t);
      float4 g4 = *reinterpret_cast<const float4*>(p.ml_norm_g() + l * 256 + ch);
      float4 k4 = *reinterpret_cast<const float4*>(p.ml_skip() + l * 256 + ch);
      float4 c4 = *reinterpret_cast<const float4*>(p.cc() + tg * 256 + ch);
      float4 o4 = *reinterpret_cast<const float4*>(p.P5() + tg * 1280 + 512 + ch);
      float r0 = (hv[0] * rn * g4.x + k4.x * c4.x) * sigmoidf_(o4.x);
      float r1 = (hv[1] * rn * g4.y + k4.y * c4.y) * sigmoidf_(o4.y);
      float r2 = (hv[2] * rn * g4.z + k4.z * c4.z) * sigmoidf_(o4.z);
      float r3 = (hv[3] * rn * g4.w + k4.w * c4.w) * sigmoidf_(o4.w);
      *reinterpret_cast<uint2*>(p.xn() + tg * 1024 + 512 + ch) = make_uint2(pack2(r0, r1), pack2(r2, r3));
    }
  }
}

__device__ __forceinline__ void ph_cmlp(const Params& p, int l, char* smem, int bid, int nblk) {
  const int tid = tid_opaque(), lane = tid & 63, w = tid >> 6;
  float* s_vg = reinterpret_cast<float*>(smem);
  float* s_ws = s_vg + 128 * 64;
  float* s_r = s_ws + 128 * 33;
  for (int u = bid; u < 544; u += nblk) {
    const int g = u & 3, ci = u >> 2;
    const bool samp = ci >= 128;
    const int L = samp ? 64 : 128;
    const int token0 = samp ? NPROMPT + (ci - 128) * 64 : ci * 128;
    __syncthreads();
    for (int r = w; r < L; r += 4) {
      float4 v = *reinterpret_cast<const float4*>(p.P5() + (size_t)(token0 + r) * 1280 + 1024 + lane * 4);
      float ss = v.x * v.x + v.y * v.y + v.z * v.z + v.w * v.w;
      ss = wave_sum(ss);
      if (lane == 0) s_r[r] = rsqrtf(ss * (1.f / 256.f) + EPS);
    }
    __syncthreads();
    for (int i = tid; i < L * 16; i += 256) {
      int s = i >> 4, d4 = (i & 15) * 4;
      float4 v = *reinterpret_cast<const float4*>(p.P5() + (size_t)(token0 + s) * 1280 + 1024 + g * 64 + d4);
      float4 gn = *reinterpret_cast<const float4*>(p.cm_norm_g() + l * 256 + g * 64 + d4);
      float r = s_r[s];
      float4 o = make_float4(v.x * r * gn.x, v.y * r * gn.y, v.z * r * gn.z, v.w * r * gn.w);
      *reinterpret_cast<float4*>(s_vg + s * 64 + d4) = o;
      if (samp) {
        int ts = token0 - NPROMPT + s;
        *reinterpret_cast<float4*>(p.out + O_CMV_S + (size_t)l * (512 * 256) + (size_t)ts * 256 + g * 64 + d4) = o;
      }
    }
    const int ty = tid >> 4, tx = tid & 15;
    float acc[8][4];
#pragma unroll
    for (int i = 0; i < 8; ++i)
#pragma unroll
      for (int j = 0; j < 4; ++j) acc[i][j] = 0.f;
    const float* wsg = p.cm_ws() + (size_t)(l * 4 + g) * 128 * 128;
    for (int s0 = 0; s0 < L; s0 += 32) {
      __syncthreads();
      for (int i = tid; i < L * 32; i += 256) {
        int t = i >> 5, ss = i & 31;
        s_ws[t * 33 + ss] = (s0 + ss <= t) ? wsg[t * 128 + s0 + ss] : 0.f;
      }
      __syncthreads();
      if (ty * 8 < L) {
        for (int ss = 0; ss < 32; ++ss) {
          float4 v4 = *reinterpret_cast<const float4*>(s_vg + (s0 + ss) * 64 + tx * 4);
#pragma unroll
          for (int i = 0; i < 8; ++i) {
            float wv = s_ws[(ty * 8 + i) * 33 + ss];
            acc[i][0] += wv * v4.x; acc[i][1] += wv * v4.y; acc[i][2] += wv * v4.z; acc[i][3] += wv * v4.w;
          }
        }
      }
    }
    if (ty * 8 < L) {
#pragma unroll
      for (int i = 0; i < 8; ++i) {
        const int t = ty * 8 + i;
        const float bb = p.cm_b()[(l * 4 + g) * 128 + t];
        const size_t tg = (size_t)(token0 + t);
        float4 u4 = *reinterpret_cast<const float4*>(p.P5() + tg * 1280 + 768 + g * 64 + tx * 4);
        *reinterpret_cast<uint2*>(p.xn() + tg * 1024 + 768 + g * 64 + tx * 4) =
            make_uint2(pack2(u4.x * (acc[i][0] + bb), u4.y * (acc[i][1] + bb)), pack2(u4.z * (acc[i][2] + bb), u4.w * (acc[i][3] + bb)));
      }
    }
  }
}

__device__ __forceinline__ int mono_key(float v) { int b = __float_as_int(v); return b ^ ((b >> 31) & 0x7FFFFFFF); }
__device__ __forceinline__ float mono_val(int k) { int b = k ^ ((k >> 31) & 0x7FFFFFFF); return __int_as_float(b); }

#define INS16(L, kv)                                   \
  {                                                    \
    int _v = (kv);                                     \
    _Pragma("unroll") for (int _j = 0; _j < 16; ++_j) { \
      int _t = max(L[_j], _v);                         \
      _v = min(L[_j], _v);                             \
      L[_j] = _t;                                      \
    }                                                  \
  }

__device__ __forceinline__ void ph_topk(const Params& p, int l, char* smem, int bid, int nblk) {
  const int tid = tid_opaque(), lane = tid & 63, w = tid >> 6;
  float* s_tile = reinterpret_cast<float*>(smem) + w * (64 * 33);
  int* s_list = reinterpret_cast<int*>(smem + 4 * 64 * 33 * 4) + w * (2 * 16 * 64);
  float* s_ss = reinterpret_cast<float*>(smem + 4 * 64 * 33 * 4 + 4 * 2 * 16 * 64 * 4) + w * 64;
  for (int u = bid * 4 + w; u < 264 * 8; u += nblk * 4) {
    const int tg = u >> 3, h = u & 7;
    const int t0 = tg * 64;
#pragma unroll 2
    for (int i = 0; i < 32; ++i) {
      const int tt = 2 * i + (lane >> 5);
      uint4 qv = *reinterpret_cast<const uint4*>(p.qp() + (size_t)(t0 + tt) * 2048 + h * 256 + (lane & 31) * 8);
      float a0 = bf_lo(qv.x), a1 = bf_hi(qv.x), a2 = bf_lo(qv.y), a3 = bf_hi(qv.y);
      float a4 = bf_lo(qv.z), a5 = bf_hi(qv.z), a6 = bf_lo(qv.w), a7 = bf_hi(qv.w);
      float ss = a0 * a0 + a1 * a1 + a2 * a2 + a3 * a3 + a4 * a4 + a5 * a5 + a6 * a6 + a7 * a7;
      ss = swap16_sum(row16_sum(ss));
      if ((lane & 31) == 0) s_ss[tt] = ss;
    }
    int L1[16], L2[16];
#pragma unroll
    for (int j = 0; j < 16; ++j) { L1[j] = (int)0x80000000; L2[j] = (int)0x80000000; }
#pragma unroll
    for (int c = 0; c < 2; ++c) {
#pragma unroll 1
      for (int ps = 0; ps < 4; ++ps) {
        const float* src = p.sc() + (size_t)t0 * 2048 + h * 256 + c * 128 + ps * 32;
#pragma unroll
        for (int j = 0; j < 8; ++j) {
          int tt = (lane >> 3) + 8 * j, f4 = lane & 7;
          float4 v = *reinterpret_cast<const float4*>(src + (size_t)tt * 2048 + f4 * 4);
          float* d = s_tile + tt * 33 + f4 * 4;
          d[0] = v.x; d[1] = v.y; d[2] = v.z; d[3] = v.w;
        }
#pragma unroll 4
        for (int s = 0; s < 32; ++s) {
          float v = s_tile[lane * 33 + s];
          int key = (mono_key(v) & ~127) | (127 - (ps * 32 + s));
          if (c == 0) INS16(L1, key) else INS16(L2, key)
        }
      }
    }
#pragma unroll
    for (int j = 0; j < 16; ++j) { s_list[(0 * 16 + j) * 64 + lane] = 127 - (L1[j] & 127); s_list[(1 * 16 + j) * 64 + lane] = 127 - (L2[j] & 127); }
    float v1[16], v2[16];
#pragma unroll
    for (int j = 0; j < 16; ++j) { v1[j] = mono_val(L1[j] & ~127); v2[j] = mono_val(L2[j] & ~127); }
    int LC[16];
#pragma unroll
    for (int j = 0; j < 16; ++j) LC[j] = (int)0x80000000;
#pragma unroll
    for (int i = 0; i < 16; ++i)
#pragma unroll
      for (int j = 0; j < 16; ++j)
        if ((i + 1) * (j + 1) <= 16) {
          int key = (mono_key(v1[i] + v2[j]) & ~255) | (255 - (i * 16 + j));
          INS16(LC, key)
        }
    const float scale = rsqrtf(s_ss[lane] * (1.f / 256.f) + EPS);
    float vs[16]; float den = 0.f;
    const float top = mono_val(LC[0] & ~255);
#pragma unroll
    for (int k = 0; k < 16; ++k) { vs[k] = __expf((mono_val(LC[k] & ~255) - top) * scale); den += vs[k]; }
    const float inv = 1.f / den;
    const size_t ob = (size_t)(t0 + lane) * 128 + h * 16;
#pragma unroll
    for (int k4 = 0; k4 < 4; ++k4) {
      int ee[4]; float gg[4], su[4];
#pragma unroll
      for (int q = 0; q < 4; ++q) {
        int k = k4 * 4 + q;
        int ci = 255 - (LC[k] & 255);
        int i1 = s_list[(0 * 16 + (ci >> 4)) * 64 + lane];
        int i2 = s_list[(1 * 16 + (ci & 15)) * 64 + lane];
        ee[q] = i1 * 128 + i2;
        gg[q] = vs[k] * inv * p.vs()[l * 16384 + ee[q]];
        su[q] = p.us()[l * 16384 + ee[q]];
      }
      *reinterpret_cast<int4*>(p.eidx() + ob + k4 * 4) = make_int4(ee[0], ee[1], ee[2], ee[3]);
      *reinterpret_cast<float4*>(p.egate() + ob + k4 * 4) = make_float4(gg[0], gg[1], gg[2], gg[3]);
      *reinterpret_cast<float4*>(p.esu() + ob + k4 * 4) = make_float4(su[0], su[1], su[2], su[3]);
    }
  }
}

__device__ __forceinline__ float dot16_fp8(const float* xf, uint4 u) {
  f32x2 a0 = __builtin_amdgcn_cvt_pk_f32_fp8(u.x, false), a1 = __builtin_amdgcn_cvt_pk_f32_fp8(u.x, true);
  f32x2 a2 = __builtin_amdgcn_cvt_pk_f32_fp8(u.y, false), a3 = __builtin_amdgcn_cvt_pk_f32_fp8(u.y, true);
  f32x2 a4 = __builtin_amdgcn_cvt_pk_f32_fp8(u.z, false), a5 = __builtin_amdgcn_cvt_pk_f32_fp8(u.z, true);
  f32x2 a6 = __builtin_amdgcn_cvt_pk_f32_fp8(u.w, false), a7 = __builtin_amdgcn_cvt_pk_f32_fp8(u.w, true);
  float s0 = xf[0] * a0.x, s1 = xf[1] * a0.y;
  s0 = fmaf(xf[2], a1.x, s0); s1 = fmaf(xf[3], a1.y, s1);
  s0 = fmaf(xf[4], a2.x, s0); s1 = fmaf(xf[5], a2.y, s1);
  s0 = fmaf(xf[6], a3.x, s0); s1 = fmaf(xf[7], a3.y, s1);
  s0 = fmaf(xf[8], a4.x, s0); s1 = fmaf(xf[9], a4.y, s1);
  s0 = fmaf(xf[10], a5.x, s0); s1 = fmaf(xf[11], a5.y, s1);
  s0 = fmaf(xf[12], a6.x, s0); s1 = fmaf(xf[13], a6.y, s1);
  s0 = fmaf(xf[14], a7.x, s0); s1 = fmaf(xf[15], a7.y, s1);
  return s0 + s1;
}
__device__ __forceinline__ void axpy16_fp8(float* y, float wgt, uint4 v) {
  f32x2 a0 = __builtin_amdgcn_cvt_pk_f32_fp8(v.x, false), a1 = __builtin_amdgcn_cvt_pk_f32_fp8(v.x, true);
  f32x2 a2 = __builtin_amdgcn_cvt_pk_f32_fp8(v.y, false), a3 = __builtin_amdgcn_cvt_pk_f32_fp8(v.y, true);
  f32x2 a4 = __builtin_amdgcn_cvt_pk_f32_fp8(v.z, false), a5 = __builtin_amdgcn_cvt_pk_f32_fp8(v.z, true);
  f32x2 a6 = __builtin_amdgcn_cvt_pk_f32_fp8(v.w, false), a7 = __builtin_amdgcn_cvt_pk_f32_fp8(v.w, true);
  y[0] = fmaf(wgt, a0.x, y[0]); y[1] = fmaf(wgt, a0.y, y[1]); y[2] = fmaf(wgt, a1.x, y[2]); y[3] = fmaf(wgt, a1.y, y[3]);
  y[4] = fmaf(wgt, a2.x, y[4]); y[5] = fmaf(wgt, a2.y, y[5]); y[6] = fmaf(wgt, a3.x, y[6]); y[7] = fmaf(wgt, a3.y, y[7]);
  y[8] = fmaf(wgt, a4.x, y[8]); y[9] = fmaf(wgt, a4.y, y[9]); y[10] = fmaf(wgt, a5.x, y[10]); y[11] = fmaf(wgt, a5.y, y[11]);
  y[12] = fmaf(wgt, a6.x, y[12]); y[13] = fmaf(wgt, a6.y, y[13]); y[14] = fmaf(wgt, a7.x, y[14]); y[15] = fmaf(wgt, a7.y, y[15]);
}

template <bool DRY>
__device__ __forceinline__ void ph_gather(const Params& p, int l, int bid, int nblk) {
  const int lane = tid_opaque() & 63, w = tid_opaque() >> 6;
  const unsigned char* u8 = p.ub8() + (size_t)l * 16384 * 1024;
  const unsigned char* v8 = p.vb8() + (size_t)l * 16384 * 1024;
  const unsigned loff = (unsigned)lane * 16u;
  for (int t = bid * 4 + w; t < NTOK; t += nblk * 4) {
    float xf[16];
    {
      const uint4 xa = *reinterpret_cast<const uint4*>(p.xn() + (size_t)t * 1024 + lane * 16);
      const uint4 xb = *reinterpret_cast<const uint4*>(p.xn() + (size_t)t * 1024 + lane * 16 + 8);
      xf[0] = bf_lo(xa.x); xf[1] = bf_hi(xa.x); xf[2] = bf_lo(xa.y); xf[3] = bf_hi(xa.y);
      xf[4] = bf_lo(xa.z); xf[5] = bf_hi(xa.z); xf[6] = bf_lo(xa.w); xf[7] = bf_hi(xa.w);
      xf[8] = bf_lo(xb.x); xf[9] = bf_hi(xb.x); xf[10] = bf_lo(xb.y); xf[11] = bf_hi(xb.y);
      xf[12] = bf_lo(xb.z); xf[13] = bf_hi(xb.z); xf[14] = bf_lo(xb.w); xf[15] = bf_hi(xb.w);
    }
    const int e_lo = p.eidx()[(size_t)t * 128 + lane], e_hi = p.eidx()[(size_t)t * 128 + 64 + lane];
    const float g_lo = p.egate()[(size_t)t * 128 + lane], g_hi = p.egate()[(size_t)t * 128 + 64 + lane];
    const float s_lo = p.esu()[(size_t)t * 128 + lane], s_hi = p.esu()[(size_t)t * 128 + 64 + lane];
    float y[16];
#pragma unroll
    for (int i = 0; i < 16; ++i) y[i] = 0.f;
#pragma unroll 1
    for (int k0 = 0; k0 < 128; k0 += 8) {
      uint4 ur[8], vr[8];
#pragma unroll
      for (int q = 0; q < 8; ++q) {
        const int kk = (k0 & 63) + q;
        const int e = (k0 < 64) ? __builtin_amdgcn_readlane(e_lo, kk) : __builtin_amdgcn_readlane(e_hi, kk);
        ur[q] = *reinterpret_cast<const uint4*>(u8 + (size_t)e * 1024 + loff);
        vr[q] = *reinterpret_cast<const uint4*>(v8 + (size_t)e * 1024 + loff);
      }
#pragma unroll
      for (int q = 0; q < 8; ++q) {
        const int kk = (k0 & 63) + q;
        const float gt = __int_as_float((k0 < 64) ? __builtin_amdgcn_readlane(__float_as_int(g_lo), kk) : __builtin_amdgcn_readlane(__float_as_int(g_hi), kk));
        const float su = __int_as_float((k0 < 64) ? __builtin_amdgcn_readlane(__float_as_int(s_lo), kk) : __builtin_amdgcn_readlane(__float_as_int(s_hi), kk));
        float d = wave_sum(dot16_fp8(xf, ur[q])) * su;
        const float wgt = gt * gelu_exact(d);
        axpy16_fp8(y, wgt, vr[q]);
      }
    }
    if (DRY) {
#pragma unroll
      for (int i = 0; i < 16; ++i) asm volatile("" ::"v"(y[i]));
      continue;
    }
    float* xr = p.x() + (size_t)t * 1024 + lane * 16;
#pragma unroll
    for (int j = 0; j < 4; ++j) {
      float4 a = reinterpret_cast<float4*>(xr)[j];
      a.x += y[4 * j]; a.y += y[4 * j + 1]; a.z += y[4 * j + 2]; a.w += y[4 * j + 3];
      reinterpret_cast<float4*>(xr)[j] = a;
    }
  }
}

enum { PH_PREP = 0, PH_NORM1, PH_GEMM_IN, PH_ATTN, PH_MLCONV, PH_MCHAIN, PH_MLU, PH_MLSCAN, PH_MLOUT, PH_CMLP,
       PH_GEMM_OUT, PH_NORM2, PH_GEMM_PQ, PH_GEMM_SC, PH_TOPK, PH_GATHER, PH_FINAL };

__device__ __forceinline__ Params phase_params(const Params& kp, bool with_inputs) {
  Params q;
  size_t z = 0;
  asm volatile("" : "+s"(z));
  q.out = kp.out + z;
  q.ws = kp.ws + z;
  q.in[0] = kp.in[0] + z;
  q.in[1] = kp.in[1] + z;
  if (with_inputs) {
#pragma unroll
    for (int i = 2; i < 30; ++i) q.in[i] = kp.in[i] + z;
  }
  return q;
}


#define XB_TMO      128
#define XB_XCNT(j)  (256  + 64 * (j))
#define XB_XSUB(j)  (1280 + 64 * (j))
#define XB_XGEN(j)  (2304 + 64 * (j))
#define XB_TOP      3328
#define XB_TOPGEN   3392
#define XCD_BAR_WORDS 3456
#define XB_SPIN_CAP (1u << 22)
#define LAS __attribute__((address_space(3)))
__device__ __forceinline__ unsigned xb_ld(unsigned* p)              { return __hip_atomic_load(p, __ATOMIC_RELAXED, __HIP_MEMORY_SCOPE_AGENT); }
__device__ __forceinline__ unsigned xb_add(unsigned* p, unsigned v) { return __hip_atomic_fetch_add(p, v, __ATOMIC_RELAXED, __HIP_MEMORY_SCOPE_AGENT); }
__device__ __forceinline__ unsigned xb_xcc_id() { return (unsigned)__builtin_amdgcn_s_getreg((3 << 11) | 20) & 0xFu; }
#define XB_SPIN(cond, bar) do { unsigned _sp = 0; while (cond) { __builtin_amdgcn_s_sleep(1); \
    if ((++_sp & 255u) == 0u) { if (xb_ld(&(bar)[XB_TMO])) break; if (_sp > XB_SPIN_CAP) { atomicAdd(&(bar)[XB_TMO], 1u); break; } } } } while (0)

struct XcdBarrier { unsigned* bar; unsigned x; volatile LAS unsigned* st; };

__device__ __forceinline__ XcdBarrier xcd_barrier_post(unsigned* bar, volatile LAS unsigned* st) {
  XcdBarrier b; b.bar = bar; b.x = xb_xcc_id(); b.st = st;
  if (threadIdx.x == 0) (void)xb_add(&bar[XB_XCNT(b.x)], 1u);
  return b;
}
__device__ __forceinline__ void xcd_barrier_complete(unsigned* bar, unsigned x, unsigned& nloc, unsigned& nx) {
  const unsigned G = gridDim.x * gridDim.y * gridDim.z;
  unsigned sum, cnt, mine, sp = 0u;
  for (;;) {
    sum = 0u; cnt = 0u; mine = 0u;
#pragma unroll
    for (unsigned j = 0; j < 16; ++j) { const unsigned c = xb_ld(&bar[XB_XCNT(j)]); sum += c; cnt += (c > 0u) ? 1u : 0u; mine = (j == x) ? c : mine; }
    if (sum == G) break;
    __builtin_amdgcn_s_sleep(1);
    if ((++sp & 255u) == 0u) { if (xb_ld(&bar[XB_TMO])) break; if (sp > XB_SPIN_CAP) { atomicAdd(&bar[XB_TMO], 1u); break; } }
  }
  nloc = mine > 0u ? mine : 1u; nx = cnt > 0u ? cnt : 1u;
}
__device__ __forceinline__ void xcd_barrier(const XcdBarrier& b) {
  asm volatile("s_waitcnt vmcnt(0)" ::: "memory");
  __syncthreads();
  if (threadIdx.x == 0) {
    unsigned* bar = b.bar;
    __builtin_amdgcn_s_waitcnt(0);
    unsigned nloc = b.st[0], nx = b.st[1];
    if (nloc == 0u) { xcd_barrier_complete(bar, b.x, nloc, nx); b.st[0] = nloc; b.st[1] = nx; }
    const unsigned old = xb_add(&bar[XB_XSUB(b.x)], 1u);
    const unsigned gen = old / nloc;
    if (old + 1u == (gen + 1u) * nloc) {
      __builtin_amdgcn_fence(__ATOMIC_RELEASE, "agent");
      asm volatile("s_waitcnt vmcnt(0)" ::: "memory");
      const unsigned og = xb_add(&bar[XB_TOP], 1u);
      const unsigned tg = og / nx;
      if (og + 1u == (tg + 1u) * nx) xb_add(&bar[XB_TOPGEN], 1u);
      else XB_SPIN(xb_ld(&bar[XB_TOPGEN]) == tg, bar);
      __builtin_amdgcn_fence(__ATOMIC_ACQUIRE, "agent");
      xb_add(&bar[XB_XGEN(b.x)], 1u);
      asm volatile("s_waitcnt vmcnt(0)" ::: "memory");
    } else {
      XB_SPIN(xb_ld(&bar[XB_XGEN(b.x)]) == gen, bar);
      __builtin_amdgcn_fence(__ATOMIC_ACQUIRE, "agent");
      asm volatile("s_waitcnt vmcnt(0)" ::: "memory");
    }
  }
  __syncthreads();
}

#define GSYNC() xcd_barrier(xb)
#define PP(wi) phase_params(p, wi)
#define BN bid_opaque(bid), nblk_opaque(nblk)

template <int L>
__device__ __forceinline__ void layer_phases(const Params& p, char* smem, const XcdBarrier& xb, int bid, int nblk) {
  ph_rmsnorm<0>(PP(false), L, BN);
  GSYNC();
  ph_gemm<EPI_WIN>(PP(false), L, smem, BN);
  GSYNC();
  ph_attn(PP(false), L, smem, BN);
  ph_mlconv(PP(false), L, smem, BN);
  ph_mchain(PP(false), L, BN);
  ph_cmlp(PP(false), L, smem, BN);
  GSYNC();
  ph_mlU(PP(false), L, smem, BN);
  GSYNC();
  ph_mlscan(PP(false), L, BN);
  GSYNC();
  ph_mlout(PP(false), L, smem, BN);
  GSYNC();
  ph_gemm<EPI_WOUT>(PP(false), L, smem, BN);
  GSYNC();
  ph_rmsnorm<1>(PP(false), L, BN);
  GSYNC();
  ph_gemm<EPI_PQ>(PP(false), L, smem, BN);
  GSYNC();
  ph_gemm<EPI_SC>(PP(false), L, smem, BN);
  GSYNC();
  ph_topk(PP(false), L, smem, BN);
  GSYNC();
  ph_gather<false>(PP(false), L, BN);
  GSYNC();
}

__global__ void __launch_bounds__(256, 2) mega_kernel(Params p) {
  __shared__ __attribute__((aligned(16))) char smem[SMEM_BYTES];
  __shared__ uint4 xb_words;
  cg::grid_group grid = cg::this_grid();
  const int bid = blockIdx.x, nblk = gridDim.x;
  if (threadIdx.x == 0) xb_words = make_uint4(0u, 0u, 0u, 0u);
  __syncthreads();
  XcdBarrier xb = xcd_barrier_post(reinterpret_cast<unsigned*>(p.ws), (volatile LAS unsigned*)&xb_words);
  grid.sync();
  ph_prep(PP(true), smem, BN);
  GSYNC();
  layer_phases<0>(p, smem, xb, bid, nblk);
  layer_phases<1>(p, smem, xb, bid, nblk);
  ph_rmsnorm<2>(PP(false), 0, BN);
}

static inline size_t align_up(size_t v, size_t a) { return (v + a - 1) / a * a; }

extern "C" void kernel_launch(void* const* d_in, const int* in_sizes, int n_in, void* d_out, int out_size, void* d_ws,
                              size_t ws_size, hipStream_t stream) {
  Params p{};
  for (int i = 0; i < 30; ++i) p.in[i] = reinterpret_cast<const float*>(d_in[i]);
  p.out = reinterpret_cast<float*>(d_out);
  p.ws = reinterpret_cast<char*>(d_ws);
  if (WS_NEED > ws_size) { fprintf(stderr, "workspace too small: need %zu have %zu\n", (size_t)WS_NEED, ws_size); return; }
  static int grid_blocks = 0;
  if (!grid_blocks) {
    int dev = 0, cus = 0, per_cu = 0;
    hipGetDevice(&dev);
    hipDeviceGetAttribute(&cus, hipDeviceAttributeMultiprocessorCount, dev);
    hipOccupancyMaxActiveBlocksPerMultiprocessor(&per_cu, mega_kernel, 256, 0);
    if (per_cu > 2) per_cu = 2;
    if (per_cu < 1) per_cu = 1;
    grid_blocks = cus * per_cu;
  }
  hipMemsetAsync(d_ws, 0, 16384, stream);
  void* args[] = {&p};
  hipError_t e = hipLaunchCooperativeKernel((void*)mega_kernel, dim3(grid_blocks), dim3(256), args, 0, stream);
  if (e != hipSuccess) fprintf(stderr, "cooperative launch failed: %s (grid %d)\n", hipGetErrorString(e), grid_blocks);
}
```

Before: 3.505 ms.

## Use fp32 MFMA in mLSTM/chunk-MLP phases, direct-to-LDS GEMM loads, XCD tile order

Replaces the scalar FMA register-tiled matmuls in ph_mlconv, ph_mlU, ph_mlout and ph_cmlp with 32x32x2 fp32 MFMA helpers. It folds the serial ph_mchain pass into ph_mlconv (per-chunk prefix sums and tail maxima) and ph_mlU (a readlane scan rebuilds the running max). The GEMM now loads tiles straight into LDS with global_load_lds instead of staging them in registers, and remaps tile indices so that 8 consecutive M-tiles land on the same XCD. PROBE macros that duplicate phases for timing are added but are off by default. The risks are the extra redundant scan work in ph_mlU and any change in fp32 accumulation order.

Result: faster. 3.359 ms (-4.2%).

```diff
diff --git a/kernel.hip b/kernel.hip
--- a/kernel.hip
+++ b/kernel.hip
@@ -90,7 +90,8 @@
 constexpr size_t WS_mnx = al256(WS_mst + (NCU_UNITS*4));
 constexpr size_t WS_wcs = al256(WS_mnx + (NCU_UNITS*4));
 constexpr size_t WS_FLs = al256(WS_wcs + (NCU_UNITS*4));
-constexpr size_t WS_U = al256(WS_FLs + (NCU_UNITS*4));
+constexpr size_t WS_mxt = al256(WS_FLs + (NCU_UNITS*4));
+constexpr size_t WS_U = al256(WS_mxt + (NCU_UNITS*4));
 constexpr size_t WS_un = al256(WS_U + ((size_t)NCU_UNITS*4096*4));
 constexpr size_t WS_Cst = al256(WS_un + ((size_t)NCU_UNITS*64*4));
 constexpr size_t WS_nst = al256(WS_Cst + ((size_t)NCU_UNITS*4096*4));
@@ -167,6 +168,7 @@
   __device__ __forceinline__ float* mnx() const { return reinterpret_cast<float*>(ws + WS_mnx); }
   __device__ __forceinline__ float* wcs() const { return reinterpret_cast<float*>(ws + WS_wcs); }
   __device__ __forceinline__ float* FLs() const { return reinterpret_cast<float*>(ws + WS_FLs); }
+  __device__ __forceinline__ float* mxt() const { return reinterpret_cast<float*>(ws + WS_mxt); }
   __device__ __forceinline__ float* U() const { return reinterpret_cast<float*>(ws + WS_U); }
   __device__ __forceinline__ float* un() const { return reinterpret_cast<float*>(ws + WS_un); }
   __device__ __forceinline__ float* Cst() const { return reinterpret_cast<float*>(ws + WS_Cst); }
@@ -228,6 +230,10 @@
 __device__ __forceinline__ int sgpr_opaque(int v) { asm volatile("" : "+s"(v)); return v; }
 __device__ __forceinline__ int bid_opaque(int v) { asm volatile("" : "+s"(v)); __builtin_assume(v >= 0); __builtin_assume(v < 1024); return v; }
 __device__ __forceinline__ int nblk_opaque(int v) { asm volatile("" : "+s"(v)); __builtin_assume(v >= 1); __builtin_assume(v <= 1024); return v; }
+#define LAS __attribute__((address_space(3)))
+#ifndef PROBE
+#define PROBE 0
+#endif
 #define SMEM_BYTES 73728
 
 __device__ __forceinline__ void transpose_tile(const float* __restrict__ src, int lds, bf16_t* __restrict__ dst, int K, int n0, int k0,
@@ -480,11 +486,16 @@
   char* sB = smem + 32768;
   const int ld_c = tid & 7, ld_r = tid >> 3;
 
-  for (int tile = bid; tile < MT * NT; tile += nblk) {
-    const int mt = tile / NT, nt = tile % NT;
+  const int nx = nblk >> 3;
+  constexpr int FG = MT / 8, LR = MT % 8;
+  for (int rnd = 0;; ++rnd) {
+    const int q = (nblk & 7) ? rnd * nblk + bid : rnd * nblk + (bid & 7) * nx + (bid >> 3);
+    if (q >= MT * NT) break;
+    int mt, nt;
+    if (q < FG * 8 * NT) { const int mg = q / (8 * NT), rem = q % (8 * NT); nt = rem >> 3; mt = mg * 8 + (rem & 7); }
+    else { const int q2 = q - FG * 8 * NT; nt = q2 / (LR > 0 ? LR : 1); mt = FG * 8 + q2 % (LR > 0 ? LR : 1); }
     const bf16_t* Ag = A + (size_t)(mt * 128) * lda + ((EPI == EPI_SC) ? nt * 128 : 0);
     const bf16_t* Bg = Bt + (size_t)(nt * 128) * ldb;
-    uint4 ra[4], rb[4];
     f32x16 acc[2][2];
 #pragma unroll
     for (int i = 0; i < 2; ++i)
@@ -493,27 +504,24 @@
 #pragma unroll
         for (int r = 0; r < 16; ++r) acc[i][j][r] = 0.f;
 
-#pragma unroll
-    for (int j = 0; j < 4; ++j) {
-      ra[j] = *reinterpret_cast<const uint4*>(Ag + (size_t)(ld_r + 32 * j) * lda + ld_c * 8);
-      rb[j] = *reinterpret_cast<const uint4*>(Bg + (size_t)(ld_r + 32 * j) * ldb + ld_c * 8);
-    }
-#pragma unroll
-    for (int j = 0; j < 4; ++j) {
-      int row = ld_r + 32 * j; int pc = ld_c ^ ((row >> 1) & 7);
-      *reinterpret_cast<uint4*>(sA + row * 128 + pc * 16) = ra[j];
-      *reinterpret_cast<uint4*>(sB + row * 128 + pc * 16) = rb[j];
-    }
+    const int g_row = w * 32 + (lane >> 3);
+    const int g_pc = lane & 7;
+    const bf16_t* Ath = Ag + (size_t)g_row * lda;
+    const bf16_t* Bth = Bg + (size_t)g_row * ldb;
+#define GEMM_STAGE(KT, BUF)                                                                                          \
+  _Pragma("unroll") for (int j = 0; j < 4; ++j) {                                                                    \
+    const int row = g_row + 8 * j;                                                                                   \
+    const int cch = g_pc ^ ((row >> 1) & 7);                                                                         \
+    __builtin_amdgcn_global_load_lds((const unsigned*)(Ath + (size_t)(8 * j) * lda + (KT) * 64 + cch * 8),           \
+                                     (LAS unsigned*)(sA + (BUF) * 16384 + (w * 4 + j) * 1024 + lane * 16), 16, 0, 0); \
+    __builtin_amdgcn_global_load_lds((const unsigned*)(Bth + (size_t)(8 * j) * ldb + (KT) * 64 + cch * 8),           \
+                                     (LAS unsigned*)(sB + (BUF) * 16384 + (w * 4 + j) * 1024 + lane * 16), 16, 0, 0); \
+  }
+    GEMM_STAGE(0, 0)
     __syncthreads();
     for (int kt = 0; kt < NK; ++kt) {
       const int buf = kt & 1;
-      if (kt + 1 < NK) {
-#pragma unroll
-        for (int j = 0; j < 4; ++j) {
-          ra[j] = *reinterpret_cast<const uint4*>(Ag + (size_t)(ld_r + 32 * j) * lda + (kt + 1) * 64 + ld_c * 8);
-          rb[j] = *reinterpret_cast<const uint4*>(Bg + (size_t)(ld_r + 32 * j) * ldb + (kt + 1) * 64 + ld_c * 8);
-        }
-      }
+      if (kt + 1 < NK) { GEMM_STAGE(kt + 1, buf ^ 1) }
       const char* cA = sA + buf * 16384;
       const char* cB = sB + buf * 16384;
 #pragma unroll
@@ -534,16 +542,6 @@
 #pragma unroll
           for (int j = 0; j < 2; ++j)
             acc[i][j] = __builtin_amdgcn_mfma_f32_32x32x16_bf16(af[i], bfr[j], acc[i][j], 0, 0, 0);
-      }
-      if (kt + 1 < NK) {
-        char* nA = sA + (buf ^ 1) * 16384;
-        char* nB = sB + (buf ^ 1) * 16384;
-#pragma unroll
-        for (int j = 0; j < 4; ++j) {
-          int row = ld_r + 32 * j; int pc = ld_c ^ ((row >> 1) & 7);
-          *reinterpret_cast<uint4*>(nA + row * 128 + pc * 16) = ra[j];
-          *reinterpret_cast<uint4*>(nB + row * 128 + pc * 16) = rb[j];
-        }
       }
       __syncthreads();
     }
@@ -792,6 +790,19 @@
   }
 }
 
+
+template <int K>
+__device__ __forceinline__ void mfma32_f32(f32x16& acc, const float* a, int a_rs, int a_ks, const float* b, int b_ks, int b_js, int lane) {
+  const float* ap = a + (lane & 31) * a_rs + (lane >> 5) * a_ks;
+  const float* bp = b + (lane >> 5) * b_ks + (lane & 31) * b_js;
+#pragma unroll 8
+  for (int k = 0; k < K; k += 2) acc = __builtin_amdgcn_mfma_f32_32x32x2f32(ap[k * a_ks], bp[k * b_ks], acc, 0, 0, 0);
+}
+__device__ __forceinline__ void zero16(f32x16& a) {
+#pragma unroll
+  for (int r = 0; r < 16; ++r) a[r] = 0.f;
+}
+
 __device__ __forceinline__ void ph_mlconv(const Params& p, int l, char* smem, int bid, int nblk) {
   const int tid = tid_opaque();
   float* s_mc = reinterpret_cast<float*>(smem);
@@ -842,58 +853,31 @@
     }
     __syncthreads();
     {
-      const int ty = tid >> 4, tx = tid & 15;
-      float aq[4][4], ak[4][4];
-#pragma unroll
-      for (int i = 0; i < 4; ++i)
-#pragma unroll
-        for (int j = 0; j < 4; ++j) { aq[i][j] = 0.f; ak[i][j] = 0.f; }
-      for (int d = 0; d < 64; ++d) {
-        float4 wq4 = *reinterpret_cast<const float4*>(s_wq + d * 64 + tx * 4);
-        float4 wk4 = *reinterpret_cast<const float4*>(s_wk + d * 64 + tx * 4);
-#pragma unroll
-        for (int i = 0; i < 4; ++i) {
-          float a = s_cc[(ty * 4 + i) * 65 + d];
-          aq[i][0] += a * wq4.x; aq[i][1] += a * wq4.y; aq[i][2] += a * wq4.z; aq[i][3] += a * wq4.w;
-          ak[i][0] += a * wk4.x; ak[i][1] += a * wk4.y; ak[i][2] += a * wk4.z; ak[i][3] += a * wk4.w;
+      const int lane = tid & 63, w = tid >> 6, ti = w >> 1, tj = w & 1;
+      f32x16 aq, ak; zero16(aq); zero16(ak);
+      mfma32_f32<64>(aq, s_cc + ti * 32 * 65, 65, 1, s_wq + tj * 32, 64, 1, lane);
+      mfma32_f32<64>(ak, s_cc + ti * 32 * 65, 65, 1, s_wk + tj * 32, 64, 1, lane);
+#pragma unroll
+      for (int r = 0; r < 16; ++r) {
+        const int t = ti * 32 + (r & 3) + 8 * (r >> 2) + 4 * (lane >> 5);
+        const size_t o = (size_t)(token0 + t) * 256 + h * 64 + tj * 32 + (lane & 31);
+        p.qm()[o] = aq[r];
+        p.km()[o] = ak[r] * 0.125f;
+      }
+      if (w == 0) {
+        const int t = token0 + lane;
+        const float lfv = p.lf()[(size_t)t * 4 + h], igv = p.ig()[(size_t)t * 4 + h];
+        float F = lfv;
+#pragma unroll
+        for (int d = 1; d < 64; d <<= 1) { float n = __shfl_up(F, d); if (lane >= d) F += n; }
+        const float FL = __shfl(F, 63);
+        const float mx = wave_max(FL - F + igv);
+        p.Fc()[(size_t)t * 4 + h] = F;
+        if (lane == 0) {
+          const int cu = samp ? 1024 + bq * 4 + h : (bq * 4 + h) * 64 + cidx;
+          p.FLs()[cu] = FL; p.mxt()[cu] = mx;
         }
       }
-#pragma unroll
-      for (int i = 0; i < 4; ++i) {
-        size_t o = (size_t)(token0 + ty * 4 + i) * 256 + h * 64 + tx * 4;
-        *reinterpret_cast<float4*>(p.qm() + o) = make_float4(aq[i][0], aq[i][1], aq[i][2], aq[i][3]);
-        *reinterpret_cast<float4*>(p.km() + o) = make_float4(ak[i][0] * 0.125f, ak[i][1] * 0.125f, ak[i][2] * 0.125f, ak[i][3] * 0.125f);
-      }
-    }
-  }
-}
-
-__device__ __forceinline__ void ph_mchain(const Params& p, int l, int bid, int nblk) {
-  const int lane = tid_opaque() & 63, w = tid_opaque() >> 6;
-  for (int u = bid * 4 + w; u < 48; u += nblk * 4) {
-    const bool samp = u >= 16;
-    int b, h, nch, token0, cu0; float m;
-    if (!samp) { b = u >> 2; h = u & 3; nch = 64; token0 = b * SEQ; cu0 = (b * 4 + h) * 64; m = 0.f; }
-    else { int us = u - 16; b = us >> 2; h = us & 3; nch = 1; token0 = NPROMPT + b * 64; cu0 = 1024 + us; m = p.st_m()[(l * 8 + b) * 4 + h]; }
-    for (int c = 0; c < nch; ++c) {
-      const int t = token0 + c * 64 + lane;
-      float lfv = p.lf()[(size_t)t * 4 + h], igv = p.ig()[(size_t)t * 4 + h];
-      float F = lfv;
-#pragma unroll
-      for (int d = 1; d < 64; d <<= 1) { float n = __shfl_up(F, d); if (lane >= d) F += n; }
-      const float FL = __shfl(F, 63);
-      const float tail = FL - F + igv;
-      const float mx = wave_max(tail);
-      const float mn = fmaxf(FL + m, mx);
-      p.Fc()[(size_t)t * 4 + h] = F;
-      if (lane == 0) {
-        p.mst()[cu0 + c] = m; p.mnx()[cu0 + c] = mn; p.wcs()[cu0 + c] = expf(FL + m - mn); p.FLs()[cu0 + c] = FL;
-      }
-      m = mn;
-    }
-    if (lane == 0) {
-      if (!samp) p.out[O_M_P + (l * 4 + b) * 4 + h] = m;
-      else p.out[O_M_S + (l * 8 + b) * 4 + h] = m;
     }
   }
 }
@@ -905,11 +889,32 @@
 
 __device__ __forceinline__ void ph_mlU(const Params& p, int l, char* smem, int bid, int nblk) {
   const int tid = tid_opaque();
+  const int lane = tid & 63, w = tid >> 6, ti = w >> 1, tj = w & 1;
   float* s_k = reinterpret_cast<float*>(smem);
   float* s_v = s_k + 4096;
   for (int cu = bid; cu < NCU_UNITS; cu += nblk) {
     int token0, h; cu_decode(cu, token0, h);
-    const float FL = p.FLs()[cu], mn = p.mnx()[cu];
+    float m0, mn, FL;
+    {
+      const bool samp = cu >= 1024;
+      const int cu0 = samp ? cu : (cu & ~63), c = samp ? 0 : (cu & 63);
+      float flv = 0.f, mxv = 0.f;
+      if (lane <= c) { flv = p.FLs()[cu0 + lane]; mxv = p.mxt()[cu0 + lane]; }
+      float m = samp ? p.st_m()[l * 32 + (cu - 1024)] : 0.f;
+      for (int j = 0; j < c; ++j) {
+        const float fj = __int_as_float(__builtin_amdgcn_readlane(__float_as_int(flv), j));
+        const float xj = __int_as_float(__builtin_amdgcn_readlane(__float_as_int(mxv), j));
+        m = fmaxf(fj + m, xj);
+      }
+      FL = __int_as_float(__builtin_amdgcn_readlane(__float_as_int(flv), c));
+      const float xc = __int_as_float(__builtin_amdgcn_readlane(__float_as_int(mxv), c));
+      m0 = m; mn = fmaxf(FL + m, xc);
+      if (tid == 0) {
+        p.mst()[cu] = m0; p.mnx()[cu] = mn; p.wcs()[cu] = expf(FL + m0 - mn);
+        if (samp) p.out[O_M_S + l * 32 + (cu - 1024)] = mn;
+        else if (c == 63) p.out[O_M_P + l * 16 + (cu >> 6)] = mn;
+      }
+    }
     __syncthreads();
     for (int i = tid; i < 1024; i += 256) {
       int s = i >> 4, d4 = (i & 15) * 4;
@@ -921,22 +926,13 @@
       *reinterpret_cast<float4*>(s_v + s * 64 + d4) = v4;
     }
     __syncthreads();
-    const int ty = tid >> 4, tx = tid & 15;
-    float a[4][4];
-#pragma unroll
-    for (int i = 0; i < 4; ++i)
-#pragma unroll
-      for (int j = 0; j < 4; ++j) a[i][j] = 0.f;
-    for (int s = 0; s < 64; ++s) {
-      float4 k4 = *reinterpret_cast<const float4*>(s_k + s * 64 + ty * 4);
-      float4 v4 = *reinterpret_cast<const float4*>(s_v + s * 64 + tx * 4);
-      float kk[4] = {k4.x, k4.y, k4.z, k4.w};
-#pragma unroll
-      for (int i = 0; i < 4; ++i) { a[i][0] += kk[i] * v4.x; a[i][1] += kk[i] * v4.y; a[i][2] += kk[i] * v4.z; a[i][3] += kk[i] * v4.w; }
-    }
-#pragma unroll
-    for (int i = 0; i < 4; ++i)
-      *reinterpret_cast<float4*>(p.U() + (size_t)cu * 4096 + (ty * 4 + i) * 64 + tx * 4) = make_float4(a[i][0], a[i][1], a[i][2], a[i][3]);
+    f32x16 acc; zero16(acc);
+    mfma32_f32<64>(acc, s_k + ti * 32, 1, 64, s_v + tj * 32, 64, 1, lane);
+#pragma unroll
+    for (int r = 0; r < 16; ++r) {
+      const int d = ti * 32 + (r & 3) + 8 * (r >> 2) + 4 * (lane >> 5);
+      p.U()[(size_t)cu * 4096 + d * 64 + tj * 32 + (lane & 31)] = acc[r];
+    }
     if (tid < 64) {
       float s0 = 0.f;
       for (int s = 0; s < 64; ++s) s0 += s_k[s * 64 + tid];
@@ -1025,31 +1021,18 @@
       s_iw[tid] = expf(F + m0 - mt);
     }
     __syncthreads();
+    const int lane = tid & 63, w = tid >> 6, ti = w >> 1, tj = w & 1;
     const int ty = tid >> 4, tx = tid & 15;
-    float acc[4][4];
-#pragma unroll
-    for (int i = 0; i < 4; ++i)
-#pragma unroll
-      for (int j = 0; j < 4; ++j) acc[i][j] = 0.f;
-    for (int d = 0; d < 64; ++d) {
-      float qv[4], kv[4];
-#pragma unroll
-      for (int i = 0; i < 4; ++i) { qv[i] = s_q[(ty * 4 + i) * 65 + d]; kv[i] = s_k[(tx * 4 + i) * 65 + d]; }
-#pragma unroll
-      for (int i = 0; i < 4; ++i)
-#pragma unroll
-        for (int j = 0; j < 4; ++j) acc[i][j] += qv[i] * kv[j];
-    }
-    __syncthreads();
-#pragma unroll
-    for (int i = 0; i < 4; ++i) {
-      const int t = ty * 4 + i;
-      const float Ft = s_F[t], mt = s_mt[t];
-#pragma unroll
-      for (int j = 0; j < 4; ++j) {
-        const int s = tx * 4 + j;
-        float v = (s <= t) ? acc[i][j] * expf(Ft + s_a[s] - mt) : 0.f;
-        s_k[t * 65 + s] = v;
+    {
+      f32x16 accS; zero16(accS);
+      mfma32_f32<64>(accS, s_q + ti * 32 * 65, 65, 1, s_k + tj * 32 * 65, 1, 65, lane);
+      __syncthreads();
+      const int s = tj * 32 + (lane & 31);
+      const float as = s_a[s];
+#pragma unroll
+      for (int r = 0; r < 16; ++r) {
+        const int t = ti * 32 + (r & 3) + 8 * (r >> 2) + 4 * (lane >> 5);
+        s_k[t * 65 + s] = (s <= t) ? accS[r] * expf(s_F[t] + as - s_mt[t]) : 0.f;
       }
     }
     __syncthreads();
@@ -1058,30 +1041,25 @@
       for (int s = 0; s < 64; ++s) { den += s_k[tid * 65 + s]; qn += s_q[tid * 65 + s] * s_n[s]; }
       s_den[tid] = den + s_iw[tid] * qn;
     }
-    float num[4][4], qc[4][4];
-#pragma unroll
-    for (int i = 0; i < 4; ++i)
-#pragma unroll
-      for (int j = 0; j < 4; ++j) { num[i][j] = 0.f; qc[i][j] = 0.f; }
-    for (int s = 0; s < 64; ++s) {
-      float4 v4 = *reinterpret_cast<const float4*>(s_v + s * 64 + tx * 4);
-      float4 c4 = *reinterpret_cast<const float4*>(s_C + s * 64 + tx * 4);
-#pragma unroll
-      for (int i = 0; i < 4; ++i) {
-        float sw = s_k[(ty * 4 + i) * 65 + s], qq = s_q[(ty * 4 + i) * 65 + s];
-        num[i][0] += sw * v4.x; num[i][1] += sw * v4.y; num[i][2] += sw * v4.z; num[i][3] += sw * v4.w;
-        qc[i][0] += qq * c4.x; qc[i][1] += qq * c4.y; qc[i][2] += qq * c4.z; qc[i][3] += qq * c4.w;
+    {
+      f32x16 accN, accC; zero16(accN); zero16(accC);
+      mfma32_f32<64>(accN, s_k + ti * 32 * 65, 65, 1, s_v + tj * 32, 64, 1, lane);
+      mfma32_f32<64>(accC, s_q + ti * 32 * 65, 65, 1, s_C + tj * 32, 64, 1, lane);
+      __syncthreads();
+#pragma unroll
+      for (int r = 0; r < 16; ++r) {
+        const int t = ti * 32 + (r & 3) + 8 * (r >> 2) + 4 * (lane >> 5);
+        s_q[t * 65 + tj * 32 + (lane & 31)] = accN[r] + s_iw[t] * accC[r];
       }
     }
     __syncthreads();
 #pragma unroll
     for (int i = 0; i < 4; ++i) {
       const int t = ty * 4 + i;
-      const float iw = s_iw[t];
       const float dn = fmaxf(fabsf(s_den[t]), expf(-s_mt[t]));
       float hv[4]; float ss = 0.f;
 #pragma unroll
-      for (int j = 0; j < 4; ++j) { hv[j] = (num[i][j] + iw * qc[i][j]) / dn; ss += hv[j] * hv[j]; }
+      for (int j = 0; j < 4; ++j) { hv[j] = s_q[t * 65 + tx * 4 + j] / dn; ss += hv[j] * hv[j]; }
       ss = row16_sum(ss);
       const float rn = rsqrtf(ss * (1.f / 64.f) + EPS);
       const int ch = h * 64 + tx * 4;
@@ -1129,12 +1107,9 @@
         *reinterpret_cast<float4*>(p.out + O_CMV_S + (size_t)l * (512 * 256) + (size_t)ts * 256 + g * 64 + d4) = o;
       }
     }
-    const int ty = tid >> 4, tx = tid & 15;
-    float acc[8][4];
-#pragma unroll
-    for (int i = 0; i < 8; ++i)
-#pragma unroll
-      for (int j = 0; j < 4; ++j) acc[i][j] = 0.f;
+    const int rtA = (w < 2) ? 3 : 2, rtB = (w < 2) ? 0 : 1, ct = w & 1;
+    const int nrt = L >> 5;
+    f32x16 accA, accB; zero16(accA); zero16(accB);
     const float* wsg = p.cm_ws() + (size_t)(l * 4 + g) * 128 * 128;
     for (int s0 = 0; s0 < L; s0 += 32) {
       __syncthreads();
@@ -1143,26 +1118,31 @@
         s_ws[t * 33 + ss] = (s0 + ss <= t) ? wsg[t * 128 + s0 + ss] : 0.f;
       }
       __syncthreads();
+      const int c = s0 >> 5;
+      if (rtA < nrt && c <= rtA) mfma32_f32<32>(accA, s_ws + rtA * 32 * 33, 33, 1, s_vg + s0 * 64 + ct * 32, 64, 1, lane);
+      if (rtB < nrt && c <= rtB) mfma32_f32<32>(accB, s_ws + rtB * 32 * 33, 33, 1, s_vg + s0 * 64 + ct * 32, 64, 1, lane);
+    }
+    __syncthreads();
+#pragma unroll
+    for (int r = 0; r < 16; ++r) {
+      const int tr = (r & 3) + 8 * (r >> 2) + 4 * (lane >> 5);
+      if (rtA < nrt) s_vg[(rtA * 32 + tr) * 64 + ct * 32 + (lane & 31)] = accA[r];
+      if (rtB < nrt) s_vg[(rtB * 32 + tr) * 64 + ct * 32 + (lane & 31)] = accB[r];
+    }
+    __syncthreads();
+    {
+      const int ty = tid >> 4, tx = tid & 15;
       if (ty * 8 < L) {
-        for (int ss = 0; ss < 32; ++ss) {
-          float4 v4 = *reinterpret_cast<const float4*>(s_vg + (s0 + ss) * 64 + tx * 4);
-#pragma unroll
-          for (int i = 0; i < 8; ++i) {
-            float wv = s_ws[(ty * 8 + i) * 33 + ss];
-            acc[i][0] += wv * v4.x; acc[i][1] += wv * v4.y; acc[i][2] += wv * v4.z; acc[i][3] += wv * v4.w;
-          }
+#pragma unroll
+        for (int i = 0; i < 8; ++i) {
+          const int t = ty * 8 + i;
+          const float bb = p.cm_b()[(l * 4 + g) * 128 + t];
+          const size_t tg = (size_t)(token0 + t);
+          float4 a4 = *reinterpret_cast<const float4*>(s_vg + t * 64 + tx * 4);
+          float4 u4 = *reinterpret_cast<const float4*>(p.P5() + tg * 1280 + 768 + g * 64 + tx * 4);
+          *reinterpret_cast<uint2*>(p.xn() + tg * 1024 + 768 + g * 64 + tx * 4) =
+              make_uint2(pack2(u4.x * (a4.x + bb), u4.y * (a4.y + bb)), pack2(u4.z * (a4.z + bb), u4.w * (a4.w + bb)));
         }
-      }
-    }
-    if (ty * 8 < L) {
-#pragma unroll
-      for (int i = 0; i < 8; ++i) {
-        const int t = ty * 8 + i;
-        const float bb = p.cm_b()[(l * 4 + g) * 128 + t];
-        const size_t tg = (size_t)(token0 + t);
-        float4 u4 = *reinterpret_cast<const float4*>(p.P5() + tg * 1280 + 768 + g * 64 + tx * 4);
-        *reinterpret_cast<uint2*>(p.xn() + tg * 1024 + 768 + g * 64 + tx * 4) =
-            make_uint2(pack2(u4.x * (acc[i][0] + bb), u4.y * (acc[i][1] + bb)), pack2(u4.z * (acc[i][2] + bb), u4.w * (acc[i][3] + bb)));
       }
     }
   }
@@ -1375,7 +1355,6 @@
 #define XB_TOPGEN   3392
 #define XCD_BAR_WORDS 3456
 #define XB_SPIN_CAP (1u << 22)
-#define LAS __attribute__((address_space(3)))
 __device__ __forceinline__ unsigned xb_ld(unsigned* p)              { return __hip_atomic_load(p, __ATOMIC_RELAXED, __HIP_MEMORY_SCOPE_AGENT); }
 __device__ __forceinline__ unsigned xb_add(unsigned* p, unsigned v) { return __hip_atomic_fetch_add(p, v, __ATOMIC_RELAXED, __HIP_MEMORY_SCOPE_AGENT); }
 __device__ __forceinline__ unsigned xb_xcc_id() { return (unsigned)__builtin_amdgcn_s_getreg((3 << 11) | 20) & 0xFu; }
@@ -1438,29 +1417,72 @@
 template <int L>
 __device__ __forceinline__ void layer_phases(const Params& p, char* smem, const XcdBarrier& xb, int bid, int nblk) {
   ph_rmsnorm<0>(PP(false), L, BN);
+#if PROBE == 11
+  GSYNC();
+  ph_rmsnorm<0>(PP(false), L, BN);
+#endif
   GSYNC();
   ph_gemm<EPI_WIN>(PP(false), L, smem, BN);
+#if PROBE == 1
+  GSYNC();
+  ph_gemm<EPI_WIN>(PP(false), L, smem, BN);
+#endif
   GSYNC();
   ph_attn(PP(false), L, smem, BN);
+#if PROBE == 4
+  GSYNC();
+  ph_attn(PP(false), L, smem, BN);
+#endif
   ph_mlconv(PP(false), L, smem, BN);
-  ph_mchain(PP(false), L, BN);
+#if PROBE == 8 || PROBE == 20
+  GSYNC();
+  ph_mlconv(PP(false), L, smem, BN);
+#endif
   ph_cmlp(PP(false), L, smem, BN);
+#if PROBE == 7 || PROBE == 20
+  GSYNC();
+  ph_cmlp(PP(false), L, smem, BN);
+#endif
   GSYNC();
   ph_mlU(PP(false), L, smem, BN);
+#if PROBE == 9 || PROBE == 20
+  GSYNC();
+  ph_mlU(PP(false), L, smem, BN);
+#endif
   GSYNC();
   ph_mlscan(PP(false), L, BN);
+#if PROBE == 10 || PROBE == 20
+  GSYNC();
+  ph_mlscan(PP(false), L, BN);
+#endif
   GSYNC();
   ph_mlout(PP(false), L, smem, BN);
+#if PROBE == 6 || PROBE == 20
+  GSYNC();
+  ph_mlout(PP(false), L, smem, BN);
+#endif
   GSYNC();
   ph_gemm<EPI_WOUT>(PP(false), L, smem, BN);
   GSYNC();
   ph_rmsnorm<1>(PP(false), L, BN);
   GSYNC();
   ph_gemm<EPI_PQ>(PP(false), L, smem, BN);
+#if PROBE == 2
+  GSYNC();
+  ph_gemm<EPI_PQ>(PP(false), L, smem, BN);
+#endif
   GSYNC();
   ph_gemm<EPI_SC>(PP(false), L, smem, BN);
+#if PROBE == 3
+  GSYNC();
+  ph_gemm<EPI_SC>(PP(false), L, smem, BN);
+#endif
   GSYNC();
   ph_topk(PP(false), L, smem, BN);
+#if PROBE == 5
+  GSYNC();
+  ph_topk(PP(false), L, smem, BN);
+#endif
   GSYNC();
   ph_gather<false>(PP(false), L, BN);
   GSYNC();
@@ -1476,6 +1498,10 @@
   XcdBarrier xb = xcd_barrier_post(reinterpret_cast<unsigned*>(p.ws), (volatile LAS unsigned*)&xb_words);
   grid.sync();
   ph_prep(PP(true), smem, BN);
+#if PROBE == 12
+  GSYNC();
+  ph_prep(PP(true), smem, BN);
+#endif
   GSYNC();
   layer_phases<0>(p, smem, xb, bid, nblk);
   layer_phases<1>(p, smem, xb, bid, nblk);
```
